# Kernel tuning notes

Hardware: AMD Instinct MI355X
Metric: run time of the kernel (lower is better)

Reference implementation:

```python
"""Hybrid bidirectional encoder trunk (DEPTH layers) applied to two request batches with the same weights.

Inputs : x_prompt (BATCH, SEQ, D_MODEL), x_sample (DEC_BATCH, DEC_SEQ, D_MODEL), then the weight arrays.
Outputs: (y_prompt (BATCH, SEQ, D_MODEL), y_sample (DEC_BATCH, DEC_SEQ, D_MODEL)).
Even layers: differential attention with ALiBi || 2-D neighbourhood attention with relative-position bias,
             one combined input projection and one output projection.
Odd layers : grouped-query attention with QK-norm and 2-D axial rotary positions.
Every layer: half-step SwiGLU FFN, token mixer, half-step SwiGLU FFN (macaron), block-final RMSNorm.
Tokens form a grid: row = t // GRID_W, column = t % GRID_W.
"""
import math
import jax, jax.numpy as jnp
from jax import lax
import numpy as np

D_MODEL = 1024
BATCH = 32
SEQ = 2048
DEPTH = 2
DEC_BATCH = 16
DEC_SEQ = 2048

GRID_W = 64
HEAD_DIM = 64
A_HEADS = D_MODEL // 256
A_V_DIM = 2 * HEAD_DIM
A_WIDTH = A_HEADS * A_V_DIM
B_HEADS = D_MODEL // 128
B_WIDTH = B_HEADS * HEAD_DIM
AB_IN = 3 * A_WIDTH + 3 * B_WIDTH
C_HEADS = D_MODEL // HEAD_DIM
C_KV_HEADS = C_HEADS // 4
C_GROUP = C_HEADS // C_KV_HEADS
C_IN = (C_HEADS + 2 * C_KV_HEADS) * HEAD_DIM
ROPE_AXIS_DIM = HEAD_DIM // 2
ROPE_THETA = 10000.0
NA_ROWS_MAX = 8
NA_COLS = 16
Q_BLOCK = 128
D_FF = 2816
NORM_EPS = 1e-6
N_EVEN = (DEPTH + 1) // 2
N_ODD = DEPTH // 2


def rms_norm(x, gain):
    xf = x.astype(jnp.float32)
    y = xf * lax.rsqrt(jnp.mean(xf * xf, axis=-1, keepdims=True) + NORM_EPS)
    return (y * gain.astype(jnp.float32)).astype(x.dtype)


def swiglu(x, w_gate, w_up, w_down):
    return (jax.nn.silu(x @ w_gate) * (x @ w_up)) @ w_down


def alibi_slopes(n_heads):
    return jnp.asarray(2.0 ** (-8.0 * np.arange(1, n_heads + 1) / n_heads), dtype=jnp.float32)


def diff_attention(q, k, v, lam):
    bsz, seq = q.shape[0], q.shape[1]
    nb = seq // Q_BLOCK
    scale = HEAD_DIM ** -0.5
    slopes = alibi_slopes(A_HEADS)
    key_pos = jnp.arange(seq)
    qb = jnp.moveaxis(q.reshape(bsz, nb, Q_BLOCK, A_HEADS, 2, HEAD_DIM), 1, 0)

    def one_block(args):
        q_blk, start = args
        s = jnp.einsum('bqhcd,bkhcd->cbhqk', q_blk, k, preferred_element_type=jnp.float32) * scale
        q_pos = start + jnp.arange(Q_BLOCK)
        dist = jnp.abs(q_pos[:, None] - key_pos[None, :]).astype(jnp.float32)
        s = s - slopes[:, None, None] * dist
        p = jax.nn.softmax(s, axis=-1)
        attn = p[0] - lam * p[1]
        return jnp.einsum('bhqk,bkhe->bqhe', attn.astype(v.dtype), v)

    starts = jnp.arange(nb) * Q_BLOCK
    out = lax.map(one_block, (qb, starts))
    return jnp.moveaxis(out, 0, 1).reshape(bsz, seq, A_HEADS, A_V_DIM)


def neighbourhood_attention(q, k, v, rpb):
    bsz, seq, n_heads, dh = q.shape
    rows = seq // GRID_W
    wr = min(NA_ROWS_MAX, rows)
    scale = dh ** -0.5
    qg = jnp.moveaxis(q.reshape(bsz, rows, GRID_W, n_heads, dh), 1, 0)
    kg = k.reshape(bsz, rows, GRID_W, n_heads, dh)
    vg = v.reshape(bsz, rows, GRID_W, n_heads, dh)
    r = jnp.arange(rows)
    row_idx = jnp.clip(r - wr // 2, 0, rows - wr)[:, None] + jnp.arange(wr)[None, :]
    c = jnp.arange(GRID_W)
    col_idx = jnp.clip(c - NA_COLS // 2, 0, GRID_W - NA_COLS)[:, None] + jnp.arange(NA_COLS)[None, :]
    dc_idx = col_idx - c[:, None] + (NA_COLS - 1)

    def one_row(args):
        q_row, rid, r0 = args
        k_nb = kg[:, rid][:, :, col_idx]
        v_nb = vg[:, rid][:, :, col_idx]
        s = jnp.einsum('bchd,brcwhd->bhcrw', q_row, k_nb, preferred_element_type=jnp.float32) * scale
        dr_idx = rid - r0 + (NA_ROWS_MAX - 1)
        bias = rpb[:, dr_idx][:, :, dc_idx]
        s = s + jnp.transpose(bias, (0, 2, 1, 3)).astype(jnp.float32)[None]
        p = jax.nn.softmax(s.reshape(bsz, n_heads, GRID_W, wr * NA_COLS), axis=-1).reshape(s.shape)
        return jnp.einsum('bhcrw,brcwhd->bchd', p.astype(v.dtype), v_nb)

    out = lax.map(one_row, (qg, row_idx, r))
    return jnp.moveaxis(out, 0, 1).reshape(bsz, seq, n_heads, dh)


def mixer_ab(h, w_in, w_out, a_q_norm, a_k_norm, a_lambda_q1, a_lambda_k1, a_lambda_q2, a_lambda_k2,
             a_sub_norm, b_q_norm, b_k_norm, b_rpb, lambda_init):
    bsz, seq, _ = h.shape
    proj = h @ w_in
    aq, ak, av, bq, bk, bv = jnp.split(
        proj, [A_WIDTH, 2 * A_WIDTH, 3 * A_WIDTH, 3 * A_WIDTH + B_WIDTH, 3 * A_WIDTH + 2 * B_WIDTH], axis=-1)
    aq = rms_norm(aq.reshape(bsz, seq, A_HEADS, 2, HEAD_DIM), a_q_norm)
    ak = rms_norm(ak.reshape(bsz, seq, A_HEADS, 2, HEAD_DIM), a_k_norm)
    av = av.reshape(bsz, seq, A_HEADS, A_V_DIM)
    lam = (jnp.exp(jnp.sum(a_lambda_q1.astype(jnp.float32) * a_lambda_k1.astype(jnp.float32)))
           - jnp.exp(jnp.sum(a_lambda_q2.astype(jnp.float32) * a_lambda_k2.astype(jnp.float32)))
           + lambda_init)
    a_out = diff_attention(aq, ak, av, lam)
    a_out = rms_norm(a_out, a_sub_norm) * (1.0 - lambda_init)
    bq = rms_norm(bq.reshape(bsz, seq, B_HEADS, HEAD_DIM), b_q_norm)
    bk = rms_norm(bk.reshape(bsz, seq, B_HEADS, HEAD_DIM), b_k_norm)
    bv = bv.reshape(bsz, seq, B_HEADS, HEAD_DIM)
    b_out = neighbourhood_attention(bq, bk, bv, b_rpb)
    merged = jnp.concatenate([a_out.reshape(bsz, seq, A_WIDTH), b_out.reshape(bsz, seq, B_WIDTH)], axis=-1)
    return merged @ w_out


def axial_rope_angles(seq_len):
    t = jnp.arange(seq_len)
    inv_freq = ROPE_THETA ** (-jnp.arange(0, ROPE_AXIS_DIM, 2, dtype=jnp.float32) / ROPE_AXIS_DIM)
    ang_row = (t // GRID_W).astype(jnp.float32)[:, None] * inv_freq[None, :]
    ang_col = (t % GRID_W).astype(jnp.float32)[:, None] * inv_freq[None, :]
    return ang_row, ang_col


def rotate(x, ang):
    xf = x.astype(jnp.float32)
    half = xf.shape[-1] // 2
    x1, x2 = xf[..., :half], xf[..., half:]
    cos = jnp.cos(ang)[None, :, None, :]
    sin = jnp.sin(ang)[None, :, None, :]
    return jnp.concatenate([x1 * cos - x2 * sin, x2 * cos + x1 * sin], axis=-1).astype(x.dtype)


def apply_axial_rope(x, ang_row, ang_col):
    return jnp.concatenate([rotate(x[..., :ROPE_AXIS_DIM], ang_row),
                            rotate(x[..., ROPE_AXIS_DIM:], ang_col)], axis=-1)


def gqa_attention(q, k, v):
    bsz, seq = q.shape[0], q.shape[1]
    nb = seq // Q_BLOCK
    scale = HEAD_DIM ** -0.5
    qb = jnp.moveaxis(q.reshape(bsz, nb, Q_BLOCK, C_KV_HEADS, C_GROUP, HEAD_DIM), 1, 0)

    def one_block(q_blk):
        s = jnp.einsum('bqkgd,bskd->bkgqs', q_blk, k, preferred_element_type=jnp.float32) * scale
        p = jax.nn.softmax(s, axis=-1)
        return jnp.einsum('bkgqs,bskd->bqkgd', p.astype(v.dtype), v)

    out = lax.map(one_block, qb)
    return jnp.moveaxis(out, 0, 1).reshape(bsz, seq, C_HEADS * HEAD_DIM)


def mixer_c(h, w_in, w_out, q_norm, k_norm):
    bsz, seq, _ = h.shape
    proj = h @ w_in
    q, k, v = jnp.split(proj, [C_HEADS * HEAD_DIM, (C_HEADS + C_KV_HEADS) * HEAD_DIM], axis=-1)
    q = rms_norm(q.reshape(bsz, seq, C_HEADS, HEAD_DIM), q_norm)
    k = rms_norm(k.reshape(bsz, seq, C_KV_HEADS, HEAD_DIM), k_norm)
    v = v.reshape(bsz, seq, C_KV_HEADS, HEAD_DIM)
    ang_row, ang_col = axial_rope_angles(seq)
    q = apply_axial_rope(q, ang_row, ang_col)
    k = apply_axial_rope(k, ang_row, ang_col)
    return gqa_attention(q, k, v) @ w_out


def trunk(x, ffn1_norm, ffn1_w_gate, ffn1_w_up, ffn1_w_down, mix_norm,
          ab_w_in, ab_w_out, a_q_norm, a_k_norm, a_lambda_q1, a_lambda_k1, a_lambda_q2, a_lambda_k2,
          a_sub_norm, b_q_norm, b_k_norm, b_rpb, c_w_in, c_w_out, c_q_norm, c_k_norm,
          ffn2_norm, ffn2_w_gate, ffn2_w_up, ffn2_w_down, final_norm):
    for layer in range(DEPTH):
        x = x + 0.5 * swiglu(rms_norm(x, ffn1_norm[layer]), ffn1_w_gate[layer], ffn1_w_up[layer], ffn1_w_down[layer])
        h = rms_norm(x, mix_norm[layer])
        i = layer // 2
        if layer % 2 == 0:
            lambda_init = 0.8 - 0.6 * math.exp(-0.3 * layer)
            x = x + mixer_ab(h, ab_w_in[i], ab_w_out[i], a_q_norm[i], a_k_norm[i],
                             a_lambda_q1[i], a_lambda_k1[i], a_lambda_q2[i], a_lambda_k2[i],
                             a_sub_norm[i], b_q_norm[i], b_k_norm[i], b_rpb[i], lambda_init)
        else:
            x = x + mixer_c(h, c_w_in[i], c_w_out[i], c_q_norm[i], c_k_norm[i])
        x = x + 0.5 * swiglu(rms_norm(x, ffn2_norm[layer]), ffn2_w_gate[layer], ffn2_w_up[layer], ffn2_w_down[layer])
        x = rms_norm(x, final_norm[layer])
    return x


def setup_inputs(seed: int = 0) -> dict:
    key = jax.random.key(seed)
    keys = jax.random.split(key, 32)

    def nrm(i, shape, scale):
        return scale * jax.random.normal(keys[i], shape, jnp.float32)

    def gain(i, shape):
        return 1.0 + 0.02 * jax.random.normal(keys[i], shape, jnp.float32)

    return {
        'x_prompt': nrm(0, (BATCH, SEQ, D_MODEL), 1.0),
        'x_sample': nrm(1, (DEC_BATCH, DEC_SEQ, D_MODEL), 1.0),
        'ffn1_norm': gain(2, (DEPTH, D_MODEL)),
        'ffn1_w_gate': nrm(3, (DEPTH, D_MODEL, D_FF), D_MODEL ** -0.5),
        'ffn1_w_up': nrm(4, (DEPTH, D_MODEL, D_FF), D_MODEL ** -0.5),
        'ffn1_w_down': nrm(5, (DEPTH, D_FF, D_MODEL), D_FF ** -0.5),
        'mix_norm': gain(6, (DEPTH, D_MODEL)),
        'ab_w_in': nrm(7, (N_EVEN, D_MODEL, AB_IN), D_MODEL ** -0.5),
        'ab_w_out': nrm(8, (N_EVEN, A_WIDTH + B_WIDTH, D_MODEL), (A_WIDTH + B_WIDTH) ** -0.5),
        'a_q_norm': gain(9, (N_EVEN, HEAD_DIM)),
        'a_k_norm': gain(10, (N_EVEN, HEAD_DIM)),
        'a_lambda_q1': nrm(11, (N_EVEN, HEAD_DIM), 0.1),
        'a_lambda_k1': nrm(12, (N_EVEN, HEAD_DIM), 0.1),
        'a_lambda_q2': nrm(13, (N_EVEN, HEAD_DIM), 0.1),
        'a_lambda_k2': nrm(14, (N_EVEN, HEAD_DIM), 0.1),
        'a_sub_norm': gain(15, (N_EVEN, A_V_DIM)),
        'b_q_norm': gain(16, (N_EVEN, HEAD_DIM)),
        'b_k_norm': gain(17, (N_EVEN, HEAD_DIM)),
        'b_rpb': nrm(18, (N_EVEN, B_HEADS, 2 * NA_ROWS_MAX - 1, 2 * NA_COLS - 1), 0.1),
        'c_w_in': nrm(19, (N_ODD, D_MODEL, C_IN), D_MODEL ** -0.5),
        'c_w_out': nrm(20, (N_ODD, C_HEADS * HEAD_DIM, D_MODEL), (C_HEADS * HEAD_DIM) ** -0.5),
        'c_q_norm': gain(21, (N_ODD, HEAD_DIM)),
        'c_k_norm': gain(22, (N_ODD, HEAD_DIM)),
        'ffn2_norm': gain(23, (DEPTH, D_MODEL)),
        'ffn2_w_gate': nrm(24, (DEPTH, D_MODEL, D_FF), D_MODEL ** -0.5),
        'ffn2_w_up': nrm(25, (DEPTH, D_MODEL, D_FF), D_MODEL ** -0.5),
        'ffn2_w_down': nrm(26, (DEPTH, D_FF, D_MODEL), D_FF ** -0.5),
        'final_norm': gain(27, (DEPTH, D_MODEL)),
    }


def reference(x_prompt, x_sample, ffn1_norm, ffn1_w_gate, ffn1_w_up, ffn1_w_down, mix_norm,
              ab_w_in, ab_w_out, a_q_norm, a_k_norm, a_lambda_q1, a_lambda_k1, a_lambda_q2, a_lambda_k2,
              a_sub_norm, b_q_norm, b_k_norm, b_rpb, c_w_in, c_w_out, c_q_norm, c_k_norm,
              ffn2_norm, ffn2_w_gate, ffn2_w_up, ffn2_w_down, final_norm):
    weights = (ffn1_norm, ffn1_w_gate, ffn1_w_up, ffn1_w_down, mix_norm,
               ab_w_in, ab_w_out, a_q_norm, a_k_norm, a_lambda_q1, a_lambda_k1, a_lambda_q2, a_lambda_k2,
               a_sub_norm, b_q_norm, b_k_norm, b_rpb, c_w_in, c_w_out, c_q_norm, c_k_norm,
               ffn2_norm, ffn2_w_gate, ffn2_w_up, ffn2_w_down, final_norm)
    y_prompt = trunk(x_prompt, *weights)
    y_sample = trunk(x_sample, *weights)
    return (y_prompt, y_sample)
```

## Files before the change

### kernel.hip

```cpp
#include <hip/hip_runtime.h>
#include <cstdio>
#include <cstdint>
#include <cmath>
namespace pg8 {
#define PG8_LAS __attribute__((address_space(3)))
typedef unsigned short bf16_t;
typedef short bf16x8 __attribute__((ext_vector_type(8)));
typedef float f32x4 __attribute__((ext_vector_type(4)));
typedef unsigned u32x4 __attribute__((ext_vector_type(4)));
constexpr int BM = 256, BK = 64, HALF = 128, HTB = HALF * BK * 2  , STAGE_BYTES = 8 * HTB, NXCD = 8, WGM = 8;

__host__ __device__ __forceinline__ int lds_byte(int r, int c) { const int st = (r >> 4) * 2 + (c >> 5), rr = r & 15, cc = c & 31, ob = rr * 64 + cc * 2; return st * 1024 + (ob ^ (((ob >> 9) & 1) << 5)); }
__host__ __device__ __forceinline__ void stage_rc(int b, int& R, int& C) { const int st = b / 1024, sb = b % 1024, swz = sb ^ (((sb >> 9) & 1) << 5); R = (st >> 1) * 16 + swz / 64; C = (st & 1) * 32 + (swz % 64) / 2; }
__host__ __device__ __forceinline__ int perm32(int rho) { const int n = rho >> 4, i = rho & 15; return 8 * (i >> 2) + 4 * n + (i & 3); }

struct Unit { int pm, pn; };
struct Gemm { const bf16_t* A; const bf16_t* Bt; int M, N, K; };

struct StaticOrder {
    int nM, nN, nwg, G, c;
    __host__ __device__ void init(int M, int N, int G_, int c_) { nM = M / BM; nN = N / BM; nwg = nM * nN; G = G_; c = c_; }
    __host__ __device__ bool next(int i, Unit& u) const {
        const long L = (long)i * G + c; if (L >= nwg) return false;
        int wgid = (int)L; { const int q = nwg / NXCD, r = nwg % NXCD, xcd = wgid % NXCD, off = wgid / NXCD; wgid = (xcd < r ? xcd * (q + 1) : r * (q + 1) + (xcd - r) * q) + off; }
        const int nig = WGM * nN, gid = wgid / nig, fm = gid * WGM, gsz = (nM - fm) < WGM ? (nM - fm) : WGM;
        u.pm = fm + ((wgid % nig) % gsz); u.pn = (wgid % nig) / gsz; return true;
    }
    __device__ __forceinline__ void a_ready(const Unit&) const {}
    __device__ __forceinline__ void done(const Unit&) const {}
};

__device__ __forceinline__ unsigned cvt_pk_bf16(float lo, float hi) { unsigned r; asm volatile("v_cvt_pk_bf16_f32 %0, %1, %2" : "=v"(r) : "v"(lo), "v"(hi)); return r; }
typedef float f32x2 __attribute__((ext_vector_type(2)));
__device__ __forceinline__ f32x2 gelu_pk(f32x2 v) {
    const f32x2 av = __builtin_elementwise_abs(v), d = av * 0.2316418882f + 1.0f;
    f32x2 t; t.x = __builtin_amdgcn_rcpf(d.x); t.y = __builtin_amdgcn_rcpf(d.y);
    f32x2 q = t * 0.5307027145f + (-0.7265760135f); q = q * t + 0.7107068705f; q = q * t + (-0.142248368f); q = q * t + 0.127414796f; q = q * t;
    const f32x2 s = (v * v) * (-0.72134752044f);
    f32x2 e; e.x = __builtin_amdgcn_exp2f(s.x); e.y = __builtin_amdgcn_exp2f(s.y);
    const f32x2 m = v * (q * e), r = v - m;
    f32x2 o; o.x = v.x < 0.f ? m.x : r.x; o.y = v.y < 0.f ? m.y : r.y; return o;
}

template <int ACT  > struct EpiBf16 {
    static constexpr bool PERM = true, AFTER_DRAIN = false; static_assert(ACT == 0 || ACT == 1, "EpiBf16: ACT is 0 (none) or 1 (gelu_pk)");
    bf16_t* O; int ldc; const float* bias; int split_cols; size_t split_stride; float scale0;
    __device__ __forceinline__ void operator()(const f32x4 (&acc)[2][2][4][2], const Unit& u, int wr, int wc, int fr, int fq) const {
        const int row0 = u.pm * BM + wr * 64 + fr; int colt = u.pn * BM; bf16_t* base = O;
        float sc = 1.f; if (split_cols) { const int t = colt / split_cols; base += (size_t)t * split_stride; colt -= t * split_cols; if (t == 0) sc = scale0; }
        const int col0 = colt + wc * 32 + 8 * fq, bcol0 = u.pn * BM + wc * 32 + 8 * fq;
        f32x4 bv[2][2];
#pragma unroll
        for (int bj = 0; bj < 2; ++bj)
#pragma unroll
            for (int n = 0; n < 2; ++n) bv[bj][n] = bias ? *(const f32x4*)(bias + bcol0 + bj * HALF + 4 * n) : (f32x4){0.f, 0.f, 0.f, 0.f};
#pragma unroll
        for (int ai = 0; ai < 2; ++ai)
#pragma unroll
            for (int m = 0; m < 4; ++m) { bf16_t* rowp = base + (size_t)(row0 + ai * HALF + m * 16) * ldc + col0;
#pragma unroll
                for (int bj = 0; bj < 2; ++bj) { f32x4 v0 = acc[ai][bj][m][0] + bv[bj][0], v1 = acc[ai][bj][m][1] + bv[bj][1];
                    if (ACT == 1) { f32x2 a = gelu_pk((f32x2){v0[0], v0[1]}), b = gelu_pk((f32x2){v0[2], v0[3]}), c = gelu_pk((f32x2){v1[0], v1[1]}), d = gelu_pk((f32x2){v1[2], v1[3]});
                        v0 = (f32x4){a.x, a.y, b.x, b.y}; v1 = (f32x4){c.x, c.y, d.x, d.y}; }
                    v0 = v0 * sc; v1 = v1 * sc; u32x4 w; w.x = cvt_pk_bf16(v0[0], v0[1]); w.y = cvt_pk_bf16(v0[2], v0[3]); w.z = cvt_pk_bf16(v1[0], v1[1]); w.w = cvt_pk_bf16(v1[2], v1[3]);
                    *(u32x4*)(rowp + bj * HALF) = w; } }
    }
};

struct EpiSwiglu {
    static constexpr bool PERM = true, AFTER_DRAIN = false;
    bf16_t* H; int ldh;
    __device__ __forceinline__ void operator()(const f32x4 (&acc)[2][2][4][2], const Unit& u, int wr, int wc, int fr, int fq) const {
        const int row0 = u.pm * BM + wr * 64 + fr; const int col0 = u.pn * HALF + wc * 32 + 8 * fq;
#pragma unroll
        for (int ai = 0; ai < 2; ++ai)
#pragma unroll
            for (int m = 0; m < 4; ++m) { bf16_t* rowp = H + (size_t)(row0 + ai * HALF + m * 16) * ldh + col0;
                float hv[8];
#pragma unroll
                for (int n = 0; n < 2; ++n)
#pragma unroll
                    for (int e = 0; e < 4; ++e) { const float g = acc[ai][0][m][n][e], up = acc[ai][1][m][n][e];
                        const float sg = __builtin_amdgcn_rcpf(1.0f + __builtin_amdgcn_exp2f(-1.4426950408889634f * g));
                        hv[n * 4 + e] = g * sg * up; }
                u32x4 w; w.x = cvt_pk_bf16(hv[0], hv[1]); w.y = cvt_pk_bf16(hv[2], hv[3]); w.z = cvt_pk_bf16(hv[4], hv[5]); w.w = cvt_pk_bf16(hv[6], hv[7]);
                *(u32x4*)rowp = w; }
    }
};
struct EpiRes {
    static constexpr bool PERM = true, AFTER_DRAIN = false;
    float* X; int ldc; float alpha;
    __device__ __forceinline__ void operator()(const f32x4 (&acc)[2][2][4][2], const Unit& u, int wr, int wc, int fr, int fq) const {
        const int row0 = u.pm * BM + wr * 64 + fr; const int col0 = u.pn * BM + wc * 32 + 8 * fq;
#pragma unroll
        for (int ai = 0; ai < 2; ++ai)
#pragma unroll
            for (int m = 0; m < 4; ++m) { float* rowp = X + (size_t)(row0 + ai * HALF + m * 16) * ldc + col0;
#pragma unroll
                for (int bj = 0; bj < 2; ++bj) { f32x4 a = *(const f32x4*)(rowp + bj * HALF), b = *(const f32x4*)(rowp + bj * HALF + 4);
                    a += acc[ai][bj][m][0] * alpha; b += acc[ai][bj][m][1] * alpha;
                    *(f32x4*)(rowp + bj * HALF) = a; *(f32x4*)(rowp + bj * HALF + 4) = b; } }
    }
};
template <class Epi, class Sched, bool ALIGN_EPI = false, bool SP2 = false>
__device__ __forceinline__ void gemm_phase(PG8_LAS unsigned char* lds, const Gemm g, const Sched& S, const Epi& E) {
    int tid_ = threadIdx.x; asm volatile("" : "+v"(tid_));
    const int tid = tid_, wid = __builtin_amdgcn_readfirstlane(tid >> 6), lane = tid & 63, wr = wid >> 2, wc = wid & 3, fr = lane & 15, fq = lane >> 4;
    const int K = g.K, nt = K / BK;
    unsigned voffA[2], voffB[2];
#pragma unroll
    for (int i = 0; i < 2; ++i) { int R, C; stage_rc(tid * 16 + i * 8192, R, C); const int Rb = Epi::PERM ? ((R & ~31) + perm32(R & 31)) : R;
        voffA[i] = (unsigned)(R * K + C) * 2u; voffB[i] = (unsigned)(Rb * K + C) * 2u; }
    const size_t kstep = (size_t)(BK * 2);
    const size_t hstep = (size_t)HALF * K * 2;
    const size_t tstep = 2 * hstep;
    const unsigned ldsw = (unsigned)wid * 1024u;
    const int aoff = lds_byte(wr * 64 + fr, fq * 8), boff = lds_byte(wc * 32 + fr, fq * 8);
#define PG8_SA(b, h) (((b) * 2 + (h)) * HTB)
#define PG8_SB(b, h) ((4 + (b) * 2 + (h)) * HTB)
#define PG8_STAGE(bufoff, gbase, voff) do { _Pragma("unroll") for (int _i = 0; _i < 2; ++_i) \
        __builtin_amdgcn_global_load_lds((const unsigned*)((const char*)(gbase) + (voff)[_i]), (PG8_LAS unsigned*)(lds + (bufoff) + ldsw + _i * 8192), 16, 0, 0); } while (0)
#define PG8_LDA(dst, b, h) do { _Pragma("unroll") for (int m = 0; m < 4; ++m) _Pragma("unroll") for (int k = 0; k < 2; ++k) dst[m][k] = *(const PG8_LAS bf16x8*)(lds + PG8_SA(b, h) + aoff + m * 2048 + k * 1024); } while (0)
#define PG8_LDB(dst, b, h) do { _Pragma("unroll") for (int n = 0; n < 2; ++n) _Pragma("unroll") for (int k = 0; k < 2; ++k) dst[n][k] = *(const PG8_LAS bf16x8*)(lds + PG8_SB(b, h) + boff + n * 2048 + k * 1024); } while (0)
#define PG8_MMA(ai, bj, At, Bt) do { __builtin_amdgcn_s_setprio(1); _Pragma("unroll") for (int m = 0; m < 4; ++m) _Pragma("unroll") for (int n = 0; n < 2; ++n) _Pragma("unroll") for (int k = 0; k < 2; ++k) \
        acc[ai][bj][m][n] = __builtin_amdgcn_mfma_f32_16x16x32_bf16(Bt[n][k], At[m][k], acc[ai][bj][m][n], 0, 0, 0); __builtin_amdgcn_s_setprio(0); } while (0)
#define PG8_WAIT_V(n) asm volatile("s_waitcnt vmcnt(" #n ")" ::: "memory")
#define PG8_WAIT_L(n) asm volatile("s_waitcnt lgkmcnt(" #n ")" ::: "memory")
#define PG8_BAR __builtin_amdgcn_s_barrier()
#define PG8_SCHED __builtin_amdgcn_sched_barrier(0)
    Unit cur, nxt; int ui = 0;
    if (!S.next(0, cur)) return;
    f32x4 acc[2][2][4][2];
#pragma unroll
    for (int a = 0; a < 2; ++a)
#pragma unroll
        for (int b = 0; b < 2; ++b)
#pragma unroll
            for (int m = 0; m < 4; ++m)
#pragma unroll
                for (int n = 0; n < 2; ++n) acc[a][b][m][n] = (f32x4){0.f, 0.f, 0.f, 0.f};
    bf16x8 At[4][2], B0[2][2], B1[2][2];
    const char* cA = (const char*)g.A + (size_t)cur.pm * tstep; const char* cB = (const char*)g.Bt + (size_t)cur.pn * tstep;
    S.a_ready(cur);
    if constexpr (SP2) {
        PG8_STAGE(PG8_SB(0, 0), cB, voffB); PG8_STAGE(PG8_SB(0, 1), cB + hstep, voffB); PG8_STAGE(PG8_SA(0, 0), cA, voffA); PG8_STAGE(PG8_SA(0, 1), cA + hstep, voffA);
        if (wr == 1) PG8_BAR;
        PG8_WAIT_V(2); PG8_BAR;
        PG8_STAGE(PG8_SB(1, 0), cB + kstep, voffB); PG8_STAGE(PG8_SA(1, 0), cA + kstep, voffA); PG8_STAGE(PG8_SB(1, 1), cB + hstep + kstep, voffB);
        PG8_WAIT_V(6); PG8_BAR;
    } else {
        PG8_STAGE(PG8_SB(0, 0), cB, voffB); PG8_STAGE(PG8_SA(0, 0), cA, voffA); PG8_STAGE(PG8_SB(0, 1), cB + hstep, voffB); PG8_STAGE(PG8_SA(0, 1), cA + hstep, voffA);
        if (wr == 1) PG8_BAR;
        PG8_WAIT_V(4); PG8_BAR;
        PG8_STAGE(PG8_SB(1, 0), cB + kstep, voffB); PG8_STAGE(PG8_SA(1, 0), cA + kstep, voffA); PG8_STAGE(PG8_SB(1, 1), cB + hstep + kstep, voffB);
        PG8_WAIT_V(6); PG8_BAR;
    }
    for (;;) {
        const bool has_next = S.next(ui + 1, nxt);
        const char* nA = has_next ? (const char*)g.A + (size_t)nxt.pm * tstep : cA; const char* nB = has_next ? (const char*)g.Bt + (size_t)nxt.pn * tstep : cB;
        for (int t = 0; t < nt; t += 2) {
            const bool last = (t == nt - 2);
            const char* a1 = cA + (size_t)(t + 1) * kstep;
            const char* a2 = last ? nA : cA + (size_t)(t + 2) * kstep; const char* b2 = last ? nB : cB + (size_t)(t + 2) * kstep;
            const char* a3 = a2 + kstep; const char* b3 = b2 + kstep;
            if (last && has_next) S.a_ready(nxt);
            if constexpr (SP2) {
            PG8_LDB(B0, 0, 0); PG8_LDB(B1, 0, 1); PG8_SCHED; PG8_LDA(At, 0, 0); PG8_STAGE(PG8_SA(1, 1), a1 + hstep, voffA);
            PG8_WAIT_V(8); PG8_WAIT_L(0); PG8_BAR; PG8_MMA(0, 0, At, B0); PG8_MMA(0, 1, At, B1); PG8_BAR; PG8_SCHED;
            PG8_LDA(At, 0, 1); PG8_STAGE(PG8_SB(0, 0), b2, voffB); PG8_STAGE(PG8_SB(0, 1), b2 + hstep, voffB); PG8_STAGE(PG8_SA(0, 0), a2, voffA);
            PG8_WAIT_V(8); PG8_WAIT_L(0); PG8_BAR; PG8_MMA(1, 0, At, B0); PG8_MMA(1, 1, At, B1); PG8_BAR; PG8_SCHED;
            PG8_LDB(B0, 1, 0); PG8_LDB(B1, 1, 1); PG8_SCHED; PG8_LDA(At, 1, 0); PG8_STAGE(PG8_SA(0, 1), a2 + hstep, voffA);
            PG8_WAIT_V(8); PG8_WAIT_L(0); PG8_BAR; PG8_MMA(0, 0, At, B0); PG8_MMA(0, 1, At, B1); PG8_BAR; PG8_SCHED;
            PG8_LDA(At, 1, 1); PG8_STAGE(PG8_SB(1, 0), b3, voffB); PG8_STAGE(PG8_SB(1, 1), b3 + hstep, voffB); PG8_STAGE(PG8_SA(1, 0), a3, voffA);
            PG8_WAIT_V(8); PG8_WAIT_L(0); PG8_BAR; PG8_MMA(1, 0, At, B0); PG8_MMA(1, 1, At, B1); PG8_BAR; PG8_SCHED;
            } else {
            PG8_LDB(B0, 0, 0); PG8_SCHED; PG8_LDA(At, 0, 0); PG8_STAGE(PG8_SA(1, 1), a1 + hstep, voffA);
            PG8_WAIT_L(8); PG8_BAR; PG8_WAIT_L(0); PG8_MMA(0, 0, At, B0); PG8_BAR; PG8_SCHED;
            PG8_LDB(B1, 0, 1); PG8_STAGE(PG8_SB(0, 0), b2, voffB);
            PG8_BAR; PG8_WAIT_L(0); PG8_MMA(0, 1, At, B1); PG8_BAR;
            PG8_LDA(At, 0, 1); PG8_STAGE(PG8_SA(0, 0), a2, voffA);
            PG8_BAR; PG8_WAIT_L(0); PG8_MMA(1, 0, At, B0); PG8_BAR; PG8_SCHED;
            PG8_STAGE(PG8_SB(0, 1), b2 + hstep, voffB);
            PG8_WAIT_V(6); PG8_BAR; PG8_MMA(1, 1, At, B1); PG8_BAR;
            PG8_LDB(B0, 1, 0); PG8_SCHED; PG8_LDA(At, 1, 0); PG8_STAGE(PG8_SA(0, 1), a2 + hstep, voffA);
            PG8_WAIT_L(8); PG8_BAR; PG8_WAIT_L(0); PG8_MMA(0, 0, At, B0); PG8_BAR; PG8_SCHED;
            PG8_LDB(B1, 1, 1); PG8_STAGE(PG8_SB(1, 0), b3, voffB);
            PG8_BAR; PG8_WAIT_L(0); PG8_MMA(0, 1, At, B1); PG8_BAR;
            PG8_LDA(At, 1, 1); PG8_STAGE(PG8_SA(1, 0), a3, voffA);
            PG8_BAR; PG8_WAIT_L(0); PG8_MMA(1, 0, At, B0); PG8_BAR; PG8_SCHED;
            PG8_STAGE(PG8_SB(1, 1), b3 + hstep, voffB);
            PG8_WAIT_V(6); PG8_BAR; PG8_MMA(1, 1, At, B1); PG8_BAR;
            }
        }
        if constexpr (ALIGN_EPI) { if (wr == 0) PG8_BAR; }
        if constexpr (!Epi::AFTER_DRAIN) { E(acc, cur, wr, wc, fr, fq); S.done(cur); }
        if (!has_next) break;
#pragma unroll
        for (int a = 0; a < 2; ++a)
#pragma unroll
            for (int b = 0; b < 2; ++b)
#pragma unroll
                for (int m = 0; m < 4; ++m)
#pragma unroll
                    for (int n = 0; n < 2; ++n) acc[a][b][m][n] = (f32x4){0.f, 0.f, 0.f, 0.f};
        cur = nxt; cA = nA; cB = nB; ++ui;
        if constexpr (ALIGN_EPI) { if (wr == 1) PG8_BAR; }
    }
    PG8_WAIT_V(0);
    if constexpr (!ALIGN_EPI) { if (wr == 0) PG8_BAR; }
    PG8_BAR;
    if constexpr (Epi::AFTER_DRAIN) { E.fused(acc, cur, wr, wc, fr, fq, lds, wid, lane); S.done(cur); }
#undef PG8_SA
#undef PG8_SB
#undef PG8_STAGE
#undef PG8_LDA
#undef PG8_LDB
#undef PG8_MMA
#undef PG8_WAIT_V
#undef PG8_WAIT_L
#undef PG8_BAR
#undef PG8_SCHED
}
}
#define N_LAUNCH_MODE 0

#include <hip/hip_cooperative_groups.h>
namespace cg = cooperative_groups;

#define LAS __attribute__((address_space(3)))
typedef unsigned short bf16;
typedef float f32x4 __attribute__((ext_vector_type(4)));
typedef float f32x16 __attribute__((ext_vector_type(16)));
typedef short bf16x8 __attribute__((ext_vector_type(8)));
typedef short s16x4 __attribute__((ext_vector_type(4)));
typedef short v4i16_t __attribute__((ext_vector_type(4)));
typedef unsigned u32x4 __attribute__((ext_vector_type(4)));
typedef unsigned u32x2 __attribute__((ext_vector_type(2)));
typedef float f32x2_t __attribute__((ext_vector_type(2)));
typedef __bf16 bf16x2_t __attribute__((ext_vector_type(2)));

constexpr int NTOK = 98304, NPROMPT = 65536, DM = 1024, DFF = 2816, SEQ = 2048, NBATCH = 48;
constexpr int LD0 = 3072, LD1 = 1536;
constexpr float EPS = 1e-6f, L2E = 1.4426950408889634f;
constexpr float QSCALE = 0.125f * L2E;
constexpr int NWAVES = 8, NTHREADS = 512;
constexpr int LDS_BYTES = 147456;
constexpr int NPHASES = 23;

constexpr size_t MiB = 1u << 20;
constexpr size_t SZ_GU = (size_t)2 * DFF * DM * 2, SZ_D = (size_t)DM * DFF * 2, SZ_FFN = SZ_GU + SZ_D;
constexpr size_t WS_FFN = 0;
constexpr size_t WS_ABIN = 4 * SZ_FFN, WS_ABOUT = WS_ABIN + (size_t)LD0 * DM * 2, WS_CIN = WS_ABOUT + (size_t)DM * DM * 2, WS_COUT = WS_CIN + (size_t)LD1 * DM * 2;
constexpr size_t WS_WEND = WS_COUT + (size_t)DM * DM * 2;
constexpr size_t WS_XN = 96 * MiB;
constexpr size_t WS_BIG = 288 * MiB;
constexpr size_t WS_STASH = 864 * MiB;
constexpr size_t WS_END = 928 * MiB;
static_assert(WS_WEND <= WS_XN && WS_XN + (size_t)NTOK * DM * 2 <= WS_BIG && WS_BIG + (size_t)NTOK * LD0 * 2 <= WS_END, "d_ws map");

struct Args { const float* in[28]; float* out; unsigned char* ws; int lo, hi, grid, pad; };
__device__ __forceinline__ int opaque_bid() { int b = blockIdx.x; asm volatile("" : "+s"(b)); return b; }
typedef const __attribute__((address_space(4))) Args* KArgs;
__device__ __forceinline__ KArgs kargs() { KArgs p = (KArgs)__builtin_amdgcn_kernarg_segment_ptr(); asm volatile("" : "+s"(p)); return p; }
#define inp(a_, i_) (kargs()->in[(i_)])
#define WSP (kargs()->ws)

__device__ __forceinline__ float wave_sum(float v) {
#pragma unroll
    for (int o = 1; o < 64; o <<= 1) v += __shfl_xor(v, o);
    return v;
}
__device__ __forceinline__ unsigned cvtpk(float lo, float hi) { f32x2_t v = {lo, hi}; bf16x2_t b = __builtin_convertvector(v, bf16x2_t); return __builtin_bit_cast(unsigned, b); }
__device__ __forceinline__ float bf2f(unsigned short h) { return __uint_as_float((unsigned)h << 16); }
__device__ __forceinline__ int clampi(int v, int lo, int hi) { return v < lo ? lo : (v > hi ? hi : v); }

__device__ __forceinline__ void tr_item(const float* W, int K, int N, bf16* WT, int mode, LAS float* scr, int item, int lane) {
    const int nblk = N / 32, kb = item / nblk, nb = item % nblk, k0 = 64 * kb, n0 = 32 * nb;
    const int drow0 = (mode == 0) ? n0 : ((n0 >> 7) * 256 + (n0 & 127) + (mode == 2 ? 128 : 0));
#pragma unroll 8
    for (int i = 0; i < 32; ++i) { const int kk = 2 * i + (lane >> 5); scr[kk * 33 + (lane & 31)] = W[(size_t)(k0 + kk) * N + n0 + (lane & 31)]; }
    asm volatile("s_waitcnt lgkmcnt(0)" ::: "memory");
    const int c = lane & 7;
#pragma unroll
    for (int j = 0; j < 4; ++j) { const int n = (lane >> 3) + 8 * j; const LAS float* s = scr + (8 * c) * 33 + n;
        u32x4 o; o.x = cvtpk(s[0 * 33], s[1 * 33]); o.y = cvtpk(s[2 * 33], s[3 * 33]); o.z = cvtpk(s[4 * 33], s[5 * 33]); o.w = cvtpk(s[6 * 33], s[7 * 33]);
        *(u32x4*)(WT + (size_t)(drow0 + n) * K + k0 + 8 * c) = o; }
    asm volatile("s_waitcnt lgkmcnt(0)" ::: "memory");
}

__device__ __forceinline__ void convert_weights(const Args& a, LAS unsigned char* lds, int gw, int ngw, int wave, int lane) {
    LAS float* scr = (LAS float*)(lds + wave * 16384);
    constexpr int I_F = (DM / 64) * (DFF / 32);
    constexpr int I_FFN = 4 * 3 * I_F;
    constexpr int I_ABIN = (DM / 64) * (LD0 / 32), I_SQ = (DM / 64) * (DM / 32), I_CIN = (DM / 64) * (LD1 / 32);
    constexpr int NITEMS = I_FFN + I_ABIN + I_SQ + I_CIN + I_SQ;
    for (int it = gw; it < NITEMS; it += ngw) {
        if (it < I_FFN) {
            const int i = it / (3 * I_F), r = it % (3 * I_F), which = r / I_F, item = r % I_F, l = i >> 1, f = i & 1;
            bf16* gu = (bf16*)(WSP + WS_FFN + (size_t)i * SZ_FFN); bf16* dn = (bf16*)(WSP + WS_FFN + (size_t)i * SZ_FFN + SZ_GU);
            const size_t woff = (size_t)l * DM * DFF;
            if (which == 0)      tr_item(inp(a, f ? 24 : 3) + woff, DM, DFF, gu, 1, scr, item, lane);
            else if (which == 1) tr_item(inp(a, f ? 25 : 4) + woff, DM, DFF, gu, 2, scr, item, lane);
            else                 tr_item(inp(a, f ? 26 : 5) + woff, DFF, DM, dn, 0, scr, item, lane);
            continue;
        }
        int r = it - I_FFN;
        if (r < I_ABIN) { tr_item(inp(a, 7), DM, LD0, (bf16*)(WSP + WS_ABIN), 0, scr, r, lane); continue; } r -= I_ABIN;
        if (r < I_SQ) { tr_item(inp(a, 8), DM, DM, (bf16*)(WSP + WS_ABOUT), 0, scr, r, lane); continue; } r -= I_SQ;
        if (r < I_CIN) { tr_item(inp(a, 19), DM, LD1, (bf16*)(WSP + WS_CIN), 0, scr, r, lane); continue; } r -= I_CIN;
        tr_item(inp(a, 20), DM, DM, (bf16*)(WSP + WS_COUT), 0, scr, r, lane);
    }
}

__device__ __forceinline__ void norm_phase(const float* xp, const float* xs, const float* g1, const float* g2, float* of32, bf16* obf, int mode, int gw, int ngw, int lane) {
    f32x4 ga[4], gb[4];
#pragma unroll
    for (int j = 0; j < 4; ++j) { ga[j] = *(const f32x4*)(g1 + 4 * lane + 256 * j); gb[j] = (mode == 2) ? *(const f32x4*)(g2 + 4 * lane + 256 * j) : (f32x4){0.f, 0.f, 0.f, 0.f}; }
    for (int m = gw; m < NTOK; m += ngw) {
        const float* xrow = (mode == 1 && m >= NPROMPT) ? xs + (size_t)(m - NPROMPT) * DM : xp + (size_t)m * DM;
        f32x4 v[4]; float ss = 0.f;
#pragma unroll
        for (int j = 0; j < 4; ++j) { v[j] = *(const f32x4*)(xrow + 4 * lane + 256 * j); ss += (v[j].x * v[j].x + v[j].y * v[j].y) + (v[j].z * v[j].z + v[j].w * v[j].w); }
        const float rstd = 1.0f / sqrtf(wave_sum(ss) * (1.0f / DM) + EPS);
        f32x4 y[4];
#pragma unroll
        for (int j = 0; j < 4; ++j) y[j] = v[j] * rstd * ga[j];
        if (mode == 1) {
#pragma unroll
            for (int j = 0; j < 4; ++j) *(f32x4*)(of32 + (size_t)m * DM + 4 * lane + 256 * j) = v[j];
        }
        if (mode >= 2) {
#pragma unroll
            for (int j = 0; j < 4; ++j) *(f32x4*)(of32 + (size_t)m * DM + 4 * lane + 256 * j) = y[j];
        }
        if (mode == 2) {
            float s2 = 0.f;
#pragma unroll
            for (int j = 0; j < 4; ++j) s2 += (y[j].x * y[j].x + y[j].y * y[j].y) + (y[j].z * y[j].z + y[j].w * y[j].w);
            const float r2 = 1.0f / sqrtf(wave_sum(s2) * (1.0f / DM) + EPS);
#pragma unroll
            for (int j = 0; j < 4; ++j) y[j] = y[j] * r2 * gb[j];
        }
        if (mode != 3) {
#pragma unroll
            for (int j = 0; j < 4; ++j) { u32x2 w; w.x = cvtpk(y[j].x, y[j].y); w.y = cvtpk(y[j].z, y[j].w); *(u32x2*)(obf + (size_t)m * DM + 4 * lane + 256 * j) = w; }
        }
    }
}

__device__ __forceinline__ void qknorm_phase(const Args& a, int layer, bf16* qkv, int gtid, int gthreads, int lane) {
    const int cpr = layer == 0 ? 256 : 160, ld = layer == 0 ? LD0 : LD1;
    const long total = (long)NTOK * cpr;
    const int l8 = lane & 7;
    for (long idx = gtid; idx < total; idx += gthreads) {
        const int m = (int)(idx / cpr), ch = (int)(idx % cpr);
        int col; const float* g; bool isq;
        if (layer == 0) { col = ch < 128 ? ch * 8 : 1536 + (ch - 128) * 8;
            if (col < 512) { g = inp(a, 9); isq = true; } else if (col < 1024) { g = inp(a, 10); isq = false; } else if (col < 2048) { g = inp(a, 16); isq = true; } else { g = inp(a, 17); isq = false; } }
        else { col = ch * 8; if (col < 1024) { g = inp(a, 21); isq = true; } else { g = inp(a, 22); isq = false; } }
        bf16* p = qkv + (size_t)m * ld + col;
        const u32x4 raw = *(const u32x4*)p;
        float x[8];
#pragma unroll
        for (int j = 0; j < 4; ++j) { x[2 * j] = __uint_as_float(raw[j] << 16); x[2 * j + 1] = __uint_as_float(raw[j] & 0xffff0000u); }
        float ss = 0.f;
#pragma unroll
        for (int j = 0; j < 8; ++j) ss += x[j] * x[j];
        ss += __shfl_xor(ss, 1); ss += __shfl_xor(ss, 2); ss += __shfl_xor(ss, 4);
        const float rstd = 1.0f / sqrtf(ss * (1.0f / 64.0f) + EPS);
        const f32x4 g0 = *(const f32x4*)(g + l8 * 8), g1v = *(const f32x4*)(g + l8 * 8 + 4);
        x[0] *= rstd * g0.x; x[1] *= rstd * g0.y; x[2] *= rstd * g0.z; x[3] *= rstd * g0.w;
        x[4] *= rstd * g1v.x; x[5] *= rstd * g1v.y; x[6] *= rstd * g1v.z; x[7] *= rstd * g1v.w;
        if (layer == 1) {
            const int t = m & (SEQ - 1);
            const float pos = (float)((l8 >> 2) ? (t & 63) : (t >> 6));
            const bool second = (l8 >> 1) & 1;
#pragma unroll
            for (int j = 0; j < 8; ++j) {
                const int i = (l8 & 1) * 8 + j;
                const float invf = __builtin_amdgcn_exp2f(-(float)i * (13.287712379549449f / 16.0f));
                const float ang = pos * invf;
                const float cs = __cosf(ang), sn = __sinf(ang);
                const float other = __shfl_xor(x[j], 2);
                x[j] = second ? (x[j] * cs + other * sn) : (x[j] * cs - other * sn);
            }
        }
        const float sc = isq ? QSCALE : 1.0f;
        u32x4 w; w.x = cvtpk(x[0] * sc, x[1] * sc); w.y = cvtpk(x[2] * sc, x[3] * sc); w.z = cvtpk(x[4] * sc, x[5] * sc); w.w = cvtpk(x[6] * sc, x[7] * sc);
        *(u32x4*)p = w;
    }
}

__device__ __forceinline__ int crow(int r, int hi) { return (r & 3) + 8 * (r >> 2) + 4 * hi; }
__device__ __forceinline__ s16x4 vtr(const LAS unsigned char* p) { return __builtin_bit_cast(s16x4, __builtin_amdgcn_ds_read_tr16_b64_v4i16((LAS v4i16_t*)p)); }
#define MFMA32(a, b, c) __builtin_amdgcn_mfma_f32_32x32x16_bf16((a), (b), (c), 0, 0, 0)

struct ModNone {
    __device__ __forceinline__ bool active(int) const { return true; }
    __device__ __forceinline__ void apply(f32x16&, f32x16&, int) const {}
};
struct ModAlibi {
    float slope; int qpos, hi;
    __device__ __forceinline__ bool active(int) const { return true; }
    __device__ __forceinline__ void apply(f32x16& p0, f32x16& p1, int t) const {
        const float base = (float)(qpos - t * 64 - 4 * hi);
#pragma unroll
        for (int r = 0; r < 16; ++r) { const float off = (float)((r & 3) + 8 * (r >> 2));
            p0[r] -= slope * fabsf(base - off); p1[r] -= slope * fabsf(base - (off + 32.0f)); }
    }
};
struct ModNA {
    const float* rpb_h; int r, c, cs, rs, lo, hi;
    __device__ __forceinline__ bool active(int t) const { const int rid = lo + t; return rid >= rs && rid < rs + 8; }
    __device__ __forceinline__ void apply(f32x16& p0, f32x16& p1, int t) const {
        const float* brow = rpb_h + (lo + t - r + 7) * 31;
#pragma unroll
        for (int q = 0; q < 16; ++q) { const int kc = 4 * hi + (q & 3) + 8 * (q >> 2);
            { const int idx = clampi(kc - c + 15, 0, 30); const float bias = brow[idx] * L2E; p0[q] = ((unsigned)(kc - cs) < 16u) ? p0[q] + bias : -INFINITY; }
            { const int k2 = kc + 32; const int idx = clampi(k2 - c + 15, 0, 30); const float bias = brow[idx] * L2E; p1[q] = ((unsigned)(k2 - cs) < 16u) ? p1[q] + bias : -INFINITY; } }
    }
};

template <int DV, class Mod>
__device__ __forceinline__ void attn_loop(LAS unsigned char* lds, const bf16* Kg, const bf16* Vg, int ld, int nt,
                                          const bf16x8 (&qr)[4], f32x16 (&o)[DV / 32], float& m, float& l, const Mod& mod, int tid, int lane, int r32, int hi) {
    constexpr int KROW = 144, VROW = DV * 2 + 64, VOFF = 64 * KROW;
    const int lkv = tid >> 3, lch = tid & 7;
    const bf16* kp = Kg + (size_t)lkv * ld + lch * 8;
    const bf16* vp = Vg + (size_t)lkv * ld + lch * 8;
    u32x4 kreg = *(const u32x4*)kp, vreg0 = *(const u32x4*)vp, vreg1 = (u32x4){0u, 0u, 0u, 0u};
    if (DV == 128) vreg1 = *(const u32x4*)(vp + 64);
    LAS unsigned char* kdst = lds + lkv * KROW + lch * 16;
    LAS unsigned char* vdst = lds + VOFF + lkv * VROW + lch * 16;
    const LAS unsigned char* kfr = lds + r32 * KROW + hi * 16;
    const LAS unsigned char* vfr = lds + VOFF + (4 * hi + ((lane & 15) >> 2)) * VROW + (16 * ((lane >> 4) & 1) + 4 * (lane & 3)) * 2;
    for (int t = 0; t < nt; ++t) {
        __syncthreads();
        *(LAS u32x4*)kdst = kreg; *(LAS u32x4*)vdst = vreg0; if (DV == 128) *(LAS u32x4*)(vdst + 128) = vreg1;
        __syncthreads();
        if (t + 1 < nt) { const size_t adv = (size_t)(t + 1) * 64 * ld; kreg = *(const u32x4*)(kp + adv); vreg0 = *(const u32x4*)(vp + adv); if (DV == 128) vreg1 = *(const u32x4*)(vp + adv + 64); }
        if (mod.active(t)) {
            f32x16 p0 = {}, p1 = {};
#pragma unroll
            for (int d0 = 0; d0 < 4; ++d0) {
                const bf16x8 k0 = *(const LAS bf16x8*)(kfr + d0 * 32), k1 = *(const LAS bf16x8*)(kfr + 32 * KROW + d0 * 32);
                p0 = MFMA32(k0, qr[d0], p0); p1 = MFMA32(k1, qr[d0], p1);
            }
            mod.apply(p0, p1, t);
            float mx = fmaxf(p0[0], p1[0]);
#pragma unroll
            for (int r = 1; r < 16; ++r) mx = fmaxf(mx, fmaxf(p0[r], p1[r]));
            mx = fmaxf(mx, __shfl_xor(mx, 32));
            const float mn = fmaxf(m, mx), al = __builtin_amdgcn_exp2f(m - mn);
            m = mn;
            float rs = 0.f;
#pragma unroll
            for (int r = 0; r < 16; ++r) { p0[r] = __builtin_amdgcn_exp2f(p0[r] - mn); p1[r] = __builtin_amdgcn_exp2f(p1[r] - mn); rs += p0[r] + p1[r]; }
            l = l * al + rs;
#pragma unroll
            for (int db = 0; db < DV / 32; ++db) o[db] *= al;
            bf16x8 pa[4];
            { u32x4 w;
              w.x = cvtpk(p0[0], p0[1]); w.y = cvtpk(p0[2], p0[3]); w.z = cvtpk(p0[4], p0[5]); w.w = cvtpk(p0[6], p0[7]); pa[0] = __builtin_bit_cast(bf16x8, w);
              w.x = cvtpk(p0[8], p0[9]); w.y = cvtpk(p0[10], p0[11]); w.z = cvtpk(p0[12], p0[13]); w.w = cvtpk(p0[14], p0[15]); pa[1] = __builtin_bit_cast(bf16x8, w);
              w.x = cvtpk(p1[0], p1[1]); w.y = cvtpk(p1[2], p1[3]); w.z = cvtpk(p1[4], p1[5]); w.w = cvtpk(p1[6], p1[7]); pa[2] = __builtin_bit_cast(bf16x8, w);
              w.x = cvtpk(p1[8], p1[9]); w.y = cvtpk(p1[10], p1[11]); w.z = cvtpk(p1[12], p1[13]); w.w = cvtpk(p1[14], p1[15]); pa[3] = __builtin_bit_cast(bf16x8, w); }
#pragma unroll
            for (int db = 0; db < DV / 32; ++db)
#pragma unroll
                for (int c = 0; c < 4; ++c) {
                    const s16x4 lo4 = vtr(vfr + (16 * c) * VROW + db * 64), hi4 = vtr(vfr + (16 * c + 8) * VROW + db * 64);
                    const bf16x8 vf = (bf16x8){lo4[0], lo4[1], lo4[2], lo4[3], hi4[0], hi4[1], hi4[2], hi4[3]};
                    o[db] = MFMA32(vf, pa[c], o[db]);
                    if (DV == 128 && c == 3) __builtin_amdgcn_sched_barrier(0);
                }
        }
    }
}

__device__ __forceinline__ void load_q(bf16x8 (&qr)[4], const bf16* qrow, int hi) {
#pragma unroll
    for (int d0 = 0; d0 < 4; ++d0) qr[d0] = *(const bf16x8*)(qrow + d0 * 16 + hi * 8);
}
__device__ __forceinline__ void store_o32(bf16* dst  , const f32x16& v, int hi) {
#pragma unroll
    for (int g = 0; g < 4; ++g) { u32x2 w; w.x = cvtpk(v[4 * g], v[4 * g + 1]); w.y = cvtpk(v[4 * g + 2], v[4 * g + 3]); *(u32x2*)(dst + 8 * g + 4 * hi) = w; }
}

__device__ __forceinline__ void gqa_unit(LAS unsigned char* lds, const bf16* qkv, bf16* O, int b, int head, int qb, int tid, int wid, int lane) {
    asm volatile("" : "+v"(tid));
    lane = tid & 63; const int r32 = lane & 31, hi = lane >> 5;
    const size_t tok0 = (size_t)b * SEQ, qtok = tok0 + qb * 256 + wid * 32 + r32;
    bf16x8 qr[4]; load_q(qr, qkv + qtok * LD1 + head * 64, hi);
    const bf16* Kg = qkv + tok0 * LD1 + 1024 + (head >> 2) * 64;
    f32x16 o[2]; o[0] = (f32x16){}; o[1] = (f32x16){};
    float m = -1e30f, l = 0.f;
    ModNone mod;
    attn_loop<64, ModNone>(lds, Kg, Kg + 256, LD1, SEQ / 64, qr, o, m, l, mod, tid, lane, r32, hi);
    const float inv = 1.0f / (l + __shfl_xor(l, 32));
    bf16* orow = O + qtok * DM + head * 64;
    store_o32(orow, o[0] * inv, hi); store_o32(orow + 32, o[1] * inv, hi);
}

__device__ __forceinline__ void na_unit(LAS unsigned char* lds, const bf16* qkv, bf16* O, const float* rpb, int b, int h, int g, int tid, int wid, int lane) {
    asm volatile("" : "+v"(tid));
    lane = tid & 63; const int r32 = lane & 31, hi = lane >> 5;
    const int r = 4 * g + (wid >> 1), c = 32 * (wid & 1) + r32;
    const size_t tok0 = (size_t)b * SEQ, qtok = tok0 + r * 64 + c;
    const int lo = clampi(4 * g - 4, 0, 24), hirow = clampi(4 * g - 1, 0, 24) + 7;
    bf16x8 qr[4]; load_q(qr, qkv + qtok * LD0 + 1536 + h * 64, hi);
    const bf16* Kg = qkv + (tok0 + (size_t)lo * 64) * LD0 + 2048 + h * 64;
    f32x16 o[2]; o[0] = (f32x16){}; o[1] = (f32x16){};
    float m = -1e30f, l = 0.f;
    ModNA mod; mod.rpb_h = rpb + h * 15 * 31; mod.r = r; mod.c = c; mod.cs = clampi(c - 8, 0, 48); mod.rs = clampi(r - 4, 0, 24); mod.lo = lo; mod.hi = hi;
    attn_loop<64, ModNA>(lds, Kg, Kg + 512, LD0, hirow - lo + 1, qr, o, m, l, mod, tid, lane, r32, hi);
    const float inv = 1.0f / (l + __shfl_xor(l, 32));
    bf16* orow = O + qtok * DM + 512 + h * 64;
    store_o32(orow, o[0] * inv, hi); store_o32(orow + 32, o[1] * inv, hi);
}

__device__ __forceinline__ void diff_unit(LAS unsigned char* lds, const bf16* qkv, bf16* O, float* stash  , const float* subg, float lam, float post, int b, int h, int qb, int tid, int wid, int lane) {
    asm volatile("" : "+v"(tid));
    lane = tid & 63; const int r32 = lane & 31, hi = lane >> 5;
    const int qpos = qb * 256 + wid * 32 + r32;
    const size_t tok0 = (size_t)b * SEQ, qtok = tok0 + qpos;
    ModAlibi mod; mod.slope = __builtin_amdgcn_exp2f(-2.0f * (float)(h + 1)) * L2E; mod.qpos = qpos; mod.hi = hi;
    const bf16* Vg = qkv + tok0 * LD0 + 1024 + h * 128;
#pragma unroll 1
    for (int c = 0; c < 2; ++c) {
        bf16x8 qr[4]; load_q(qr, qkv + qtok * LD0 + h * 128 + c * 64, hi);
        const bf16* Kg = qkv + tok0 * LD0 + 512 + h * 128 + c * 64;
        f32x16 o[4];
#pragma unroll
        for (int db = 0; db < 4; ++db) o[db] = (f32x16){};
        float m = -1e30f, l = 0.f;
        attn_loop<128, ModAlibi>(lds, Kg, Vg, LD0, SEQ / 64, qr, o, m, l, mod, tid, lane, r32, hi);
        const float coef = (c == 0 ? 1.0f : -lam) / (l + __shfl_xor(l, 32));
        f32x4* st = (f32x4*)(stash + (size_t)tid * 64);
        if (c == 0) {
#pragma unroll
            for (int db = 0; db < 4; ++db)
#pragma unroll
                for (int g = 0; g < 4; ++g) st[db * 4 + g] = (f32x4){o[db][4 * g], o[db][4 * g + 1], o[db][4 * g + 2], o[db][4 * g + 3]} * coef;
        } else {
            float ss = 0.f;
#pragma unroll
            for (int db = 0; db < 4; ++db)
#pragma unroll
                for (int g = 0; g < 4; ++g) { const f32x4 p = st[db * 4 + g];
#pragma unroll
                    for (int e = 0; e < 4; ++e) { o[db][4 * g + e] = p[e] + o[db][4 * g + e] * coef; ss += o[db][4 * g + e] * o[db][4 * g + e]; } }
            ss += __shfl_xor(ss, 32);
            const float rstd = post / sqrtf(ss * (1.0f / 128.0f) + EPS);
            bf16* orow = O + qtok * DM + h * 128;
#pragma unroll
            for (int db = 0; db < 4; ++db) {
                f32x16 v = o[db];
#pragma unroll
                for (int g = 0; g < 4; ++g) { const f32x4 gg = *(const f32x4*)(subg + 32 * db + 8 * g + 4 * hi);
                    v[4 * g] *= rstd * gg.x; v[4 * g + 1] *= rstd * gg.y; v[4 * g + 2] *= rstd * gg.z; v[4 * g + 3] *= rstd * gg.w; }
                store_o32(orow + 32 * db, v, hi);
            }
        }
    }
}

__global__ void __launch_bounds__(NTHREADS, 2) trunk_fwd(Args a) {
    extern __shared__ __attribute__((aligned(16))) unsigned char lds_raw[];
    LAS unsigned char* lds = (LAS unsigned char*)lds_raw;
#define G (kargs()->grid)
#define bid (opaque_bid())
#define gw (bid * NWAVES + wave)
#define ngw (G * NWAVES)
#define X (kargs()->out)
#define XN ((bf16*)(WSP + WS_XN))
#define BIG ((bf16*)(WSP + WS_BIG))

    for (int ph = kargs()->lo; ph < kargs()->hi; ++ph) {
        int tid_ = threadIdx.x; asm volatile("" : "+v"(tid_));
        const int tid = tid_, lane = tid & 63, wave = __builtin_amdgcn_readfirstlane(tid >> 6);
        if (ph == 0) {
            convert_weights(a, lds, gw, ngw, wave, lane);
            norm_phase(inp(a, 0), inp(a, 1), inp(a, 2), nullptr, X, XN, 1, gw, ngw, lane);
        } else {
            const int L = (ph - 1) / 11, s = (ph - 1) % 11;
            if (s == 0 || s == 8) {
                const int i = 2 * L + (s == 8);
                pg8::Gemm g{XN, (const bf16*)(WSP + WS_FFN + (size_t)i * SZ_FFN), NTOK, 2 * DFF, DM};
                pg8::StaticOrder S; S.init(NTOK, 2 * DFF, G, bid);
                pg8::EpiSwiglu E{BIG, DFF};
#ifndef NO_SWIGLU
                pg8::gemm_phase<pg8::EpiSwiglu, pg8::StaticOrder, true, true>(lds, g, S, E);
#endif
            } else if (s == 1 || s == 9) {
                const int i = 2 * L + (s == 9);
                pg8::Gemm g{BIG, (const bf16*)(WSP + WS_FFN + (size_t)i * SZ_FFN + SZ_GU), NTOK, DM, DFF};
                pg8::StaticOrder S; S.init(NTOK, DM, G, bid);
                pg8::EpiRes E{X, DM, 0.5f};
#ifndef NO_RES
                pg8::gemm_phase<pg8::EpiRes, pg8::StaticOrder, true, true>(lds, g, S, E);
#endif
            } else if (s == 6) {
                pg8::Gemm g{XN, (const bf16*)(WSP + (L == 0 ? WS_ABOUT : WS_COUT)), NTOK, DM, DM};
                pg8::StaticOrder S; S.init(NTOK, DM, G, bid);
                pg8::EpiRes E{X, DM, 1.0f};
#ifndef NO_RES2
                pg8::gemm_phase<pg8::EpiRes, pg8::StaticOrder, true, true>(lds, g, S, E);
#endif
            } else if (s == 3 && L == 0) {
                pg8::Gemm g{XN, (const bf16*)(WSP + WS_ABIN), NTOK, LD0, DM};
                pg8::StaticOrder S; S.init(NTOK, LD0, G, bid);
                pg8::EpiBf16<0> E{BIG, LD0, nullptr, 0, 0, 1.0f};
#ifndef NO_QKV
                pg8::gemm_phase<pg8::EpiBf16<0>, pg8::StaticOrder, true, true>(lds, g, S, E);
#endif
            } else if (s == 3) {
                pg8::Gemm g{XN, (const bf16*)(WSP + WS_CIN), NTOK, LD1, DM};
                pg8::StaticOrder S; S.init(NTOK, LD1, G, bid);
                pg8::EpiBf16<0> E{BIG, LD1, nullptr, 0, 0, 1.0f};
#ifndef NO_QKV2
                pg8::gemm_phase<pg8::EpiBf16<0>, pg8::StaticOrder, true, true>(lds, g, S, E);
#endif
            } else if (s == 2) {
                norm_phase(X, nullptr, inp(a, 6) + L * DM, nullptr, nullptr, XN, 0, gw, ngw, lane);
            } else if (s == 7) {
                norm_phase(X, nullptr, inp(a, 23) + L * DM, nullptr, nullptr, XN, 0, gw, ngw, lane);
            } else if (s == 10) {
                if (L == 0) norm_phase(X, nullptr, inp(a, 27), inp(a, 2) + DM, X, XN, 2, gw, ngw, lane);
                else        norm_phase(X, nullptr, inp(a, 27) + DM, nullptr, X, nullptr, 3, gw, ngw, lane);
            } else if (s == 4) {
                qknorm_phase(a, L, BIG, bid * NTHREADS + tid, G * NTHREADS, lane);
            } else {
                if (L == 0) {
                    const float d1 = wave_sum(inp(a, 11)[lane] * inp(a, 12)[lane]), d2 = wave_sum(inp(a, 13)[lane] * inp(a, 14)[lane]);
                    const float lambda_init = 0.2f;
                    const float lam = __expf(d1) - __expf(d2) + lambda_init;
                    for (int u = bid; u < 1536 + 3072; u += G) {
                        if (u < 1536) {
#ifndef NO_DIFF
 diff_unit(lds, BIG, XN, (float*)(WSP + WS_STASH) + (size_t)bid * 64 * NTHREADS, inp(a, 15), lam, 1.0f - lambda_init, u >> 5, (u >> 3) & 3, u & 7, tid, wave, lane);
#endif
 }
                        else { const int v = u - 1536;
#ifndef NO_NA
 na_unit(lds, BIG, XN, inp(a, 18), v >> 6, (v >> 3) & 7, v & 7, tid, wave, lane);
#endif
 }
                    }
                } else {
                    for (int u = bid; u < NBATCH * 16 * 8; u += G) {
#ifndef NO_GQA
 gqa_unit(lds, BIG, XN, u >> 7, (u >> 3) & 15, u & 7, tid, wave, lane);
#endif
 }
                }
            }
        }
        if (ph + 1 < kargs()->hi) cg::this_grid().sync();
    }
}

#undef G
#undef bid
#undef gw
#undef ngw
#undef X
#undef XN
#undef BIG
#ifndef N_LAUNCH_MODE
#define N_LAUNCH_MODE 0
#endif
extern "C" void kernel_launch(void* const* d_in, const int* in_sizes, int n_in, void* d_out, int out_size, void* d_ws, size_t ws_size, hipStream_t stream) {
    static int grid = 0;
    if (grid == 0) {
        if (n_in != 28 || out_size != NTOK * DM || ws_size < WS_END) { fprintf(stderr, "kernel_launch: unexpected shapes (n_in %d out %d ws %zu)\n", n_in, out_size, ws_size); grid = -1; return; }
        int dev = 0, cus = 0, per_cu = 0;
        if (hipGetDevice(&dev) != hipSuccess || hipDeviceGetAttribute(&cus, hipDeviceAttributeMultiprocessorCount, dev) != hipSuccess) { grid = -1; return; }
        if (hipFuncSetAttribute((const void*)trunk_fwd, hipFuncAttributeMaxDynamicSharedMemorySize, LDS_BYTES) != hipSuccess) { fprintf(stderr, "kernel_launch: hipFuncSetAttribute failed\n"); grid = -1; return; }
        if (hipOccupancyMaxActiveBlocksPerMultiprocessor(&per_cu, (const void*)trunk_fwd, NTHREADS, LDS_BYTES) != hipSuccess || per_cu < 1) { fprintf(stderr, "kernel_launch: occupancy query says %d\n", per_cu); per_cu = 1; }
        (void)hipGetLastError();
        grid = cus * 1;
    }
    if (grid < 0) return;
    Args a{};
    for (int i = 0; i < 28; ++i) a.in[i] = (const float*)d_in[i];
    a.out = (float*)d_out; a.ws = (unsigned char*)d_ws; a.grid = grid;
#if N_LAUNCH_MODE == 1
    for (int ph = 0; ph < NPHASES; ++ph) { a.lo = ph; a.hi = ph + 1; hipLaunchKernelGGL(trunk_fwd, dim3(grid), dim3(NTHREADS), LDS_BYTES, stream, a); }
#else
    a.lo = 0; a.hi = NPHASES;
    void* args[] = {&a};
    hipError_t e = hipLaunchCooperativeKernel((const void*)trunk_fwd, dim3(grid), dim3(NTHREADS), args, LDS_BYTES, stream);
    if (e != hipSuccess) fprintf(stderr, "kernel_launch: cooperative launch failed: %s (grid %d)\n", hipGetErrorString(e), grid);
#endif
}
```

Measured before the change: 12.43 ms.

## Fold RMSNorms into GEMM epilogues and use fixed-max attention softmax

Removes the standalone RMSNorm phases, cutting 23 grid-synced phases to 18. Norm gains are folded into the transposed weights, per-row sum-of-squares are accumulated with atomics in the residual GEMM epilogues, and rstd is applied in the following GEMM's epilogue. Attention drops the online running max and uses a precomputed bound from the QK-norm gains, and the K/V loads are restructured into a pipelined multi-slot LDS loop. This trades extra atomics and workspace, plus some overflow or precision risk from the fixed max, for fewer full-tensor passes and barriers.

Result: no change. 12.19 ms (-1.9%).

```diff
diff --git a/kernel.hip b/kernel.hip
--- a/kernel.hip
+++ b/kernel.hip
@@ -100,6 +100,80 @@
                 for (int bj = 0; bj < 2; ++bj) { f32x4 a = *(const f32x4*)(rowp + bj * HALF), b = *(const f32x4*)(rowp + bj * HALF + 4);
                     a += acc[ai][bj][m][0] * alpha; b += acc[ai][bj][m][1] * alpha;
                     *(f32x4*)(rowp + bj * HALF) = a; *(f32x4*)(rowp + bj * HALF + 4) = b; } }
+    }
+};
+
+__device__ __forceinline__ float row_rstd(const float* Sa, const float* Sb, int row) {
+    float r = 1.0f / sqrtf(Sa[row] * (1.0f / 1024.0f) + 1e-6f);
+    if (Sb) r *= 1.0f / sqrtf(r * r * Sb[row] * (1.0f / 1024.0f) + 1e-6f);
+    return r;
+}
+struct EpiSwiglu2 {
+    static constexpr bool PERM = true, AFTER_DRAIN = false;
+    bf16_t* H; int ldh; const float* Sa; const float* Sb;
+    __device__ __forceinline__ void operator()(const f32x4 (&acc)[2][2][4][2], const Unit& u, int wr, int wc, int fr, int fq) const {
+        const int row0 = u.pm * BM + wr * 64 + fr; const int col0 = u.pn * HALF + wc * 32 + 8 * fq;
+#pragma unroll
+        for (int ai = 0; ai < 2; ++ai)
+#pragma unroll
+            for (int m = 0; m < 4; ++m) { const int row = row0 + ai * HALF + m * 16; bf16_t* rowp = H + (size_t)row * ldh + col0;
+                const float rs = row_rstd(Sa, Sb, row);
+                float hv[8];
+#pragma unroll
+                for (int n = 0; n < 2; ++n)
+#pragma unroll
+                    for (int e = 0; e < 4; ++e) { const float g = acc[ai][0][m][n][e] * rs, up = acc[ai][1][m][n][e] * rs;
+                        const float sg = __builtin_amdgcn_rcpf(1.0f + __builtin_amdgcn_exp2f(-1.4426950408889634f * g));
+                        hv[n * 4 + e] = g * sg * up; }
+                u32x4 w; w.x = cvt_pk_bf16(hv[0], hv[1]); w.y = cvt_pk_bf16(hv[2], hv[3]); w.z = cvt_pk_bf16(hv[4], hv[5]); w.w = cvt_pk_bf16(hv[6], hv[7]);
+                *(u32x4*)rowp = w; }
+    }
+};
+struct EpiRow {
+    static constexpr bool PERM = true, AFTER_DRAIN = false;
+    bf16_t* O; int ldc; const float* Sa;
+    __device__ __forceinline__ void operator()(const f32x4 (&acc)[2][2][4][2], const Unit& u, int wr, int wc, int fr, int fq) const {
+        const int row0 = u.pm * BM + wr * 64 + fr; const int col0 = u.pn * BM + wc * 32 + 8 * fq;
+#pragma unroll
+        for (int ai = 0; ai < 2; ++ai)
+#pragma unroll
+            for (int m = 0; m < 4; ++m) { const int row = row0 + ai * HALF + m * 16; bf16_t* rowp = O + (size_t)row * ldc + col0;
+                const float rs = row_rstd(Sa, nullptr, row);
+#pragma unroll
+                for (int bj = 0; bj < 2; ++bj) { const f32x4 v0 = acc[ai][bj][m][0] * rs, v1 = acc[ai][bj][m][1] * rs;
+                    u32x4 w; w.x = cvt_pk_bf16(v0[0], v0[1]); w.y = cvt_pk_bf16(v0[2], v0[3]); w.z = cvt_pk_bf16(v1[0], v1[1]); w.w = cvt_pk_bf16(v1[2], v1[3]);
+                    *(u32x4*)(rowp + bj * HALF) = w; } }
+    }
+};
+struct EpiRes2 {
+    static constexpr bool PERM = true, AFTER_DRAIN = false;
+    float* xr; bf16_t* xb; float* S1; float* S2; const float* Sin; const float* gin; const float* gout; float alpha;
+    __device__ __forceinline__ void operator()(const f32x4 (&acc)[2][2][4][2], const Unit& u, int wr, int wc, int fr, int fq) const {
+        const int row0 = u.pm * BM + wr * 64 + fr; const int col0 = u.pn * BM + wc * 32 + 8 * fq;
+        f32x4 gi[2][2], go[2][2];
+#pragma unroll
+        for (int bj = 0; bj < 2; ++bj)
+#pragma unroll
+            for (int n = 0; n < 2; ++n) { gi[bj][n] = gin ? *(const f32x4*)(gin + col0 + bj * HALF + 4 * n) : (f32x4){1.f, 1.f, 1.f, 1.f};
+                                          go[bj][n] = gout ? *(const f32x4*)(gout + col0 + bj * HALF + 4 * n) : (f32x4){1.f, 1.f, 1.f, 1.f}; }
+#pragma unroll
+        for (int ai = 0; ai < 2; ++ai)
+#pragma unroll
+            for (int m = 0; m < 4; ++m) { const int row = row0 + ai * HALF + m * 16; float* rowp = xr + (size_t)row * 1024 + col0;
+                const float rsc = gin ? 1.0f / sqrtf(Sin[row] * (1.0f / 1024.0f) + 1e-6f) : 1.0f;
+                float s1 = 0.f, s2 = 0.f;
+#pragma unroll
+                for (int bj = 0; bj < 2; ++bj) { f32x4 a = *(const f32x4*)(rowp + bj * HALF), b = *(const f32x4*)(rowp + bj * HALF + 4);
+                    a = a * (gi[bj][0] * rsc) + acc[ai][bj][m][0] * alpha; b = b * (gi[bj][1] * rsc) + acc[ai][bj][m][1] * alpha;
+                    *(f32x4*)(rowp + bj * HALF) = a; *(f32x4*)(rowp + bj * HALF + 4) = b;
+                    s1 += (a[0] * a[0] + a[1] * a[1]) + (a[2] * a[2] + a[3] * a[3]) + (b[0] * b[0] + b[1] * b[1]) + (b[2] * b[2] + b[3] * b[3]);
+                    a = a * go[bj][0]; b = b * go[bj][1];
+                    s2 += (a[0] * a[0] + a[1] * a[1]) + (a[2] * a[2] + a[3] * a[3]) + (b[0] * b[0] + b[1] * b[1]) + (b[2] * b[2] + b[3] * b[3]);
+                    if (xb) { u32x4 w; w.x = cvt_pk_bf16(a[0], a[1]); w.y = cvt_pk_bf16(a[2], a[3]); w.z = cvt_pk_bf16(b[0], b[1]); w.w = cvt_pk_bf16(b[2], b[3]);
+                        *(u32x4*)(xb + (size_t)row * 1024 + col0 + bj * HALF) = w; } }
+                s1 += __shfl_xor(s1, 16); s1 += __shfl_xor(s1, 32); s2 += __shfl_xor(s2, 16); s2 += __shfl_xor(s2, 32);
+                if (fq == 0) { __hip_atomic_fetch_add(S1 + row, s1, __ATOMIC_RELAXED, __HIP_MEMORY_SCOPE_AGENT);
+                               if (S2) __hip_atomic_fetch_add(S2 + row, s2, __ATOMIC_RELAXED, __HIP_MEMORY_SCOPE_AGENT); } }
     }
 };
 template <class Epi, class Sched, bool ALIGN_EPI = false, bool SP2 = false>
@@ -245,7 +319,7 @@
 constexpr float QSCALE = 0.125f * L2E;
 constexpr int NWAVES = 8, NTHREADS = 512;
 constexpr int LDS_BYTES = 147456;
-constexpr int NPHASES = 23;
+constexpr int NPHASES = 18;
 
 constexpr size_t MiB = 1u << 20;
 constexpr size_t SZ_GU = (size_t)2 * DFF * DM * 2, SZ_D = (size_t)DM * DFF * 2, SZ_FFN = SZ_GU + SZ_D;
@@ -254,11 +328,13 @@
 constexpr size_t WS_WEND = WS_COUT + (size_t)DM * DM * 2;
 constexpr size_t WS_XN = 96 * MiB;
 constexpr size_t WS_BIG = 288 * MiB;
+constexpr size_t WS_S = 80 * MiB;
+constexpr size_t WS_XB2 = 832 * MiB;
 constexpr size_t WS_STASH = 864 * MiB;
-constexpr size_t WS_END = 928 * MiB;
-static_assert(WS_WEND <= WS_XN && WS_XN + (size_t)NTOK * DM * 2 <= WS_BIG && WS_BIG + (size_t)NTOK * LD0 * 2 <= WS_END, "d_ws map");
-
-struct Args { const float* in[28]; float* out; unsigned char* ws; int lo, hi, grid, pad; };
+constexpr size_t WS_END = 1024 * MiB;
+static_assert(WS_WEND <= WS_S && WS_S + 8 * (size_t)NTOK * 4 <= WS_XN && WS_BIG + (size_t)NTOK * DFF * 2 <= WS_XB2 && WS_XB2 + (size_t)NTOK * DM * 2 <= WS_END && WS_STASH + 256 * 64 * 512 * 4 <= WS_END && WS_XN + (size_t)NTOK * DM * 2 <= WS_BIG && WS_BIG + (size_t)NTOK * LD0 * 2 <= WS_END, "d_ws map");
+
+struct Args { const float* in[28]; float* out; unsigned char* ws; int lo, hi, grid, ascale; };
 __device__ __forceinline__ int opaque_bid() { int b = blockIdx.x; asm volatile("" : "+s"(b)); return b; }
 typedef const __attribute__((address_space(4))) Args* KArgs;
 __device__ __forceinline__ KArgs kargs() { KArgs p = (KArgs)__builtin_amdgcn_kernarg_segment_ptr(); asm volatile("" : "+s"(p)); return p; }
@@ -270,15 +346,21 @@
     for (int o = 1; o < 64; o <<= 1) v += __shfl_xor(v, o);
     return v;
 }
+__device__ __forceinline__ float wave_max(float v) {
+#pragma unroll
+    for (int o = 1; o < 64; o <<= 1) v = fmaxf(v, __shfl_xor(v, o));
+    return v;
+}
+__device__ __forceinline__ float uni(float v) { return __builtin_bit_cast(float, __builtin_amdgcn_readfirstlane(__builtin_bit_cast(int, v))); }
 __device__ __forceinline__ unsigned cvtpk(float lo, float hi) { f32x2_t v = {lo, hi}; bf16x2_t b = __builtin_convertvector(v, bf16x2_t); return __builtin_bit_cast(unsigned, b); }
 __device__ __forceinline__ float bf2f(unsigned short h) { return __uint_as_float((unsigned)h << 16); }
 __device__ __forceinline__ int clampi(int v, int lo, int hi) { return v < lo ? lo : (v > hi ? hi : v); }
 
-__device__ __forceinline__ void tr_item(const float* W, int K, int N, bf16* WT, int mode, LAS float* scr, int item, int lane) {
+__device__ __forceinline__ void tr_item(const float* W, int K, int N, bf16* WT, int mode, LAS float* scr, int item, int lane, const float* gk = nullptr) {
     const int nblk = N / 32, kb = item / nblk, nb = item % nblk, k0 = 64 * kb, n0 = 32 * nb;
     const int drow0 = (mode == 0) ? n0 : ((n0 >> 7) * 256 + (n0 & 127) + (mode == 2 ? 128 : 0));
 #pragma unroll 8
-    for (int i = 0; i < 32; ++i) { const int kk = 2 * i + (lane >> 5); scr[kk * 33 + (lane & 31)] = W[(size_t)(k0 + kk) * N + n0 + (lane & 31)]; }
+    for (int i = 0; i < 32; ++i) { const int kk = 2 * i + (lane >> 5); const float gg = gk ? gk[k0 + kk] : 1.0f; scr[kk * 33 + (lane & 31)] = W[(size_t)(k0 + kk) * N + n0 + (lane & 31)] * gg; }
     asm volatile("s_waitcnt lgkmcnt(0)" ::: "memory");
     const int c = lane & 7;
 #pragma unroll
@@ -299,32 +381,35 @@
             const int i = it / (3 * I_F), r = it % (3 * I_F), which = r / I_F, item = r % I_F, l = i >> 1, f = i & 1;
             bf16* gu = (bf16*)(WSP + WS_FFN + (size_t)i * SZ_FFN); bf16* dn = (bf16*)(WSP + WS_FFN + (size_t)i * SZ_FFN + SZ_GU);
             const size_t woff = (size_t)l * DM * DFF;
-            if (which == 0)      tr_item(inp(a, f ? 24 : 3) + woff, DM, DFF, gu, 1, scr, item, lane);
-            else if (which == 1) tr_item(inp(a, f ? 25 : 4) + woff, DM, DFF, gu, 2, scr, item, lane);
+            const float* gk = inp(a, f ? 23 : 2) + l * DM;
+            if (which == 0)      tr_item(inp(a, f ? 24 : 3) + woff, DM, DFF, gu, 1, scr, item, lane, gk);
+            else if (which == 1) tr_item(inp(a, f ? 25 : 4) + woff, DM, DFF, gu, 2, scr, item, lane, gk);
             else                 tr_item(inp(a, f ? 26 : 5) + woff, DFF, DM, dn, 0, scr, item, lane);
             continue;
         }
         int r = it - I_FFN;
-        if (r < I_ABIN) { tr_item(inp(a, 7), DM, LD0, (bf16*)(WSP + WS_ABIN), 0, scr, r, lane); continue; } r -= I_ABIN;
+        if (r < I_ABIN) { tr_item(inp(a, 7), DM, LD0, (bf16*)(WSP + WS_ABIN), 0, scr, r, lane, inp(a, 6)); continue; } r -= I_ABIN;
         if (r < I_SQ) { tr_item(inp(a, 8), DM, DM, (bf16*)(WSP + WS_ABOUT), 0, scr, r, lane); continue; } r -= I_SQ;
-        if (r < I_CIN) { tr_item(inp(a, 19), DM, LD1, (bf16*)(WSP + WS_CIN), 0, scr, r, lane); continue; } r -= I_CIN;
+        if (r < I_CIN) { tr_item(inp(a, 19), DM, LD1, (bf16*)(WSP + WS_CIN), 0, scr, r, lane, inp(a, 6) + DM); continue; } r -= I_CIN;
         tr_item(inp(a, 20), DM, DM, (bf16*)(WSP + WS_COUT), 0, scr, r, lane);
     }
 }
 
-__device__ __forceinline__ void norm_phase(const float* xp, const float* xs, const float* g1, const float* g2, float* of32, bf16* obf, int mode, int gw, int ngw, int lane) {
+__device__ __forceinline__ void norm_phase(const float* xp, const float* xs, const float* g1, const float* g2, float* of32, bf16* obf, int mode, int gw, int ngw, int lane, float* S0 = nullptr) {
     f32x4 ga[4], gb[4];
 #pragma unroll
-    for (int j = 0; j < 4; ++j) { ga[j] = *(const f32x4*)(g1 + 4 * lane + 256 * j); gb[j] = (mode == 2) ? *(const f32x4*)(g2 + 4 * lane + 256 * j) : (f32x4){0.f, 0.f, 0.f, 0.f}; }
+    for (int j = 0; j < 4; ++j) { ga[j] = (mode == 1) ? (f32x4){1.f, 1.f, 1.f, 1.f} : *(const f32x4*)(g1 + 4 * lane + 256 * j); gb[j] = (mode == 2) ? *(const f32x4*)(g2 + 4 * lane + 256 * j) : (f32x4){0.f, 0.f, 0.f, 0.f}; }
     for (int m = gw; m < NTOK; m += ngw) {
         const float* xrow = (mode == 1 && m >= NPROMPT) ? xs + (size_t)(m - NPROMPT) * DM : xp + (size_t)m * DM;
         f32x4 v[4]; float ss = 0.f;
 #pragma unroll
         for (int j = 0; j < 4; ++j) { v[j] = *(const f32x4*)(xrow + 4 * lane + 256 * j); ss += (v[j].x * v[j].x + v[j].y * v[j].y) + (v[j].z * v[j].z + v[j].w * v[j].w); }
-        const float rstd = 1.0f / sqrtf(wave_sum(ss) * (1.0f / DM) + EPS);
+        const float tot = wave_sum(ss);
+        const float rstd = 1.0f / sqrtf(tot * (1.0f / DM) + EPS);
         f32x4 y[4];
 #pragma unroll
-        for (int j = 0; j < 4; ++j) y[j] = v[j] * rstd * ga[j];
+        for (int j = 0; j < 4; ++j) y[j] = (mode == 1) ? v[j] : v[j] * rstd * ga[j];
+        if (mode == 1 && lane == 0) S0[m] = tot;
         if (mode == 1) {
 #pragma unroll
             for (int j = 0; j < 4; ++j) *(f32x4*)(of32 + (size_t)m * DM + 4 * lane + 256 * j) = v[j];
@@ -396,86 +481,102 @@
 #define MFMA32(a, b, c) __builtin_amdgcn_mfma_f32_32x32x16_bf16((a), (b), (c), 0, 0, 0)
 
 struct ModNone {
-    __device__ __forceinline__ bool active(int) const { return true; }
-    __device__ __forceinline__ void apply(f32x16&, f32x16&, int) const {}
+    float negM;
+    __device__ __forceinline__ void cinit(f32x16& c0, f32x16& c1, int) const {
+#pragma unroll
+        for (int r = 0; r < 16; ++r) { c0[r] = negM; c1[r] = negM; }
+    }
 };
 struct ModAlibi {
-    float slope; int qpos, hi;
-    __device__ __forceinline__ bool active(int) const { return true; }
-    __device__ __forceinline__ void apply(f32x16& p0, f32x16& p1, int t) const {
+    float negM, slope; int qpos, hi;
+    __device__ __forceinline__ void cinit(f32x16& c0, f32x16& c1, int t) const {
         const float base = (float)(qpos - t * 64 - 4 * hi);
 #pragma unroll
         for (int r = 0; r < 16; ++r) { const float off = (float)((r & 3) + 8 * (r >> 2));
-            p0[r] -= slope * fabsf(base - off); p1[r] -= slope * fabsf(base - (off + 32.0f)); }
+            c0[r] = negM - slope * fabsf(base - off); c1[r] = negM - slope * fabsf(base - (off + 32.0f)); }
     }
 };
 struct ModNA {
-    const float* rpb_h; int r, c, cs, rs, lo, hi;
-    __device__ __forceinline__ bool active(int t) const { const int rid = lo + t; return rid >= rs && rid < rs + 8; }
-    __device__ __forceinline__ void apply(f32x16& p0, f32x16& p1, int t) const {
-        const float* brow = rpb_h + (lo + t - r + 7) * 31;
+    const float* rpb_h; float negM; int r, c, cs, rs, lo, hi;
+    __device__ __forceinline__ void cinit(f32x16& c0, f32x16& c1, int t) const {
+        const int rid = lo + t; const bool rowok = rid >= rs && rid < rs + 8;
+        const float* brow = rpb_h + clampi(rid - r + 7, 0, 14) * 31;
 #pragma unroll
         for (int q = 0; q < 16; ++q) { const int kc = 4 * hi + (q & 3) + 8 * (q >> 2);
-            { const int idx = clampi(kc - c + 15, 0, 30); const float bias = brow[idx] * L2E; p0[q] = ((unsigned)(kc - cs) < 16u) ? p0[q] + bias : -INFINITY; }
-            { const int k2 = kc + 32; const int idx = clampi(k2 - c + 15, 0, 30); const float bias = brow[idx] * L2E; p1[q] = ((unsigned)(k2 - cs) < 16u) ? p1[q] + bias : -INFINITY; } }
-    }
-};
-
-template <int DV, class Mod>
+            { const int idx = clampi(kc - c + 15, 0, 30); const float bias = brow[idx] * L2E + negM; c0[q] = (rowok && (unsigned)(kc - cs) < 16u) ? bias : -INFINITY; }
+            { const int k2 = kc + 32; const int idx = clampi(k2 - c + 15, 0, 30); const float bias = brow[idx] * L2E + negM; c1[q] = (rowok && (unsigned)(k2 - cs) < 16u) ? bias : -INFINITY; } }
+    }
+};
+
+template <int DV, bool PIPE, class Mod, int VAR = 0>
 __device__ __forceinline__ void attn_loop(LAS unsigned char* lds, const bf16* Kg, const bf16* Vg, int ld, int nt,
-                                          const bf16x8 (&qr)[4], f32x16 (&o)[DV / 32], float& m, float& l, const Mod& mod, int tid, int lane, int r32, int hi) {
-    constexpr int KROW = 144, VROW = DV * 2 + 64, VOFF = 64 * KROW;
+                                          const bf16x8 (&qr)[4], f32x16 (&o)[DV / 32], float& l, const Mod& mod, int tid, int lane, int r32, int hi) {
+    constexpr int KROW = 144, VROW = DV * 2 + 64, KSLOT = 64 * KROW, VSLOT = 64 * VROW, VBASE = 3 * KSLOT;
     const int lkv = tid >> 3, lch = tid & 7;
     const bf16* kp = Kg + (size_t)lkv * ld + lch * 8;
     const bf16* vp = Vg + (size_t)lkv * ld + lch * 8;
     u32x4 kreg = *(const u32x4*)kp, vreg0 = *(const u32x4*)vp, vreg1 = (u32x4){0u, 0u, 0u, 0u};
     if (DV == 128) vreg1 = *(const u32x4*)(vp + 64);
     LAS unsigned char* kdst = lds + lkv * KROW + lch * 16;
-    LAS unsigned char* vdst = lds + VOFF + lkv * VROW + lch * 16;
+    LAS unsigned char* vdst = lds + VBASE + lkv * VROW + lch * 16;
     const LAS unsigned char* kfr = lds + r32 * KROW + hi * 16;
-    const LAS unsigned char* vfr = lds + VOFF + (4 * hi + ((lane & 15) >> 2)) * VROW + (16 * ((lane >> 4) & 1) + 4 * (lane & 3)) * 2;
+    const LAS unsigned char* vfr = lds + VBASE + (4 * hi + ((lane & 15) >> 2)) * VROW + (16 * ((lane >> 4) & 1) + 4 * (lane & 3)) * 2;
+#define ATT_LOADT(tt) do { const size_t adv_ = (size_t)(tt) * 64 * ld; kreg = *(const u32x4*)(kp + adv_); vreg0 = *(const u32x4*)(vp + adv_); if (DV == 128) vreg1 = *(const u32x4*)(vp + adv_ + 64); } while (0)
+#define ATT_STORE(slot) do { *(LAS u32x4*)(kdst + (slot) * KSLOT) = kreg; *(LAS u32x4*)(vdst + (slot) * VSLOT) = vreg0; if (DV == 128) *(LAS u32x4*)(vdst + (slot) * VSLOT + 128) = vreg1; } while (0)
+#define ATT_QK(S0, S1, slot) do { _Pragma("unroll") for (int d0 = 0; d0 < 4; ++d0) { \
+        const bf16x8 k0_ = *(const LAS bf16x8*)(kfr + (slot) * KSLOT + d0 * 32), k1_ = *(const LAS bf16x8*)(kfr + (slot) * KSLOT + 32 * KROW + d0 * 32); \
+        S0 = MFMA32(k0_, qr[d0], S0); S1 = MFMA32(k1_, qr[d0], S1); } } while (0)
+    __syncthreads();
+    ATT_STORE(0);
+    f32x16 s0, s1;
+    if (PIPE) {
+        __syncthreads();
+        ATT_LOADT(nt > 1 ? 1 : 0);
+        mod.cinit(s0, s1, 0);
+        ATT_QK(s0, s1, 0);
+    } else {
+        ATT_LOADT(nt > 1 ? 1 : 0);
+    }
+    int sc = 0, sn = 1, snn = 2;
     for (int t = 0; t < nt; ++t) {
+        if (!(VAR & 8)) ATT_STORE(sn);
         __syncthreads();
-        *(LAS u32x4*)kdst = kreg; *(LAS u32x4*)vdst = vreg0; if (DV == 128) *(LAS u32x4*)(vdst + 128) = vreg1;
-        __syncthreads();
-        if (t + 1 < nt) { const size_t adv = (size_t)(t + 1) * 64 * ld; kreg = *(const u32x4*)(kp + adv); vreg0 = *(const u32x4*)(vp + adv); if (DV == 128) vreg1 = *(const u32x4*)(vp + adv + 64); }
-        if (mod.active(t)) {
-            f32x16 p0 = {}, p1 = {};
-#pragma unroll
-            for (int d0 = 0; d0 < 4; ++d0) {
-                const bf16x8 k0 = *(const LAS bf16x8*)(kfr + d0 * 32), k1 = *(const LAS bf16x8*)(kfr + 32 * KROW + d0 * 32);
-                p0 = MFMA32(k0, qr[d0], p0); p1 = MFMA32(k1, qr[d0], p1);
+        if (!(VAR & 8)) { const int tn = t + 2 < nt ? t + 2 : nt - 1; ATT_LOADT(tn); }
+        __builtin_amdgcn_sched_barrier(0);
+        f32x16 n0, n1;
+        if (PIPE) {
+            mod.cinit(n0, n1, t + 1);
+            if (!(VAR & 4)) ATT_QK(n0, n1, sn);
+        } else {
+            mod.cinit(s0, s1, t);
+            if (!(VAR & 4)) ATT_QK(s0, s1, sc);
+        }
+        float rs = 0.f;
+#pragma unroll
+        for (int r = 0; r < 16; ++r) { if (!(VAR & 1)) { s0[r] = __builtin_amdgcn_exp2f(s0[r]); s1[r] = __builtin_amdgcn_exp2f(s1[r]); } rs += s0[r] + s1[r]; }
+        l += rs;
+        bf16x8 pa[4];
+        { u32x4 w;
+          w.x = cvtpk(s0[0], s0[1]); w.y = cvtpk(s0[2], s0[3]); w.z = cvtpk(s0[4], s0[5]); w.w = cvtpk(s0[6], s0[7]); pa[0] = __builtin_bit_cast(bf16x8, w);
+          w.x = cvtpk(s0[8], s0[9]); w.y = cvtpk(s0[10], s0[11]); w.z = cvtpk(s0[12], s0[13]); w.w = cvtpk(s0[14], s0[15]); pa[1] = __builtin_bit_cast(bf16x8, w);
+          w.x = cvtpk(s1[0], s1[1]); w.y = cvtpk(s1[2], s1[3]); w.z = cvtpk(s1[4], s1[5]); w.w = cvtpk(s1[6], s1[7]); pa[2] = __builtin_bit_cast(bf16x8, w);
+          w.x = cvtpk(s1[8], s1[9]); w.y = cvtpk(s1[10], s1[11]); w.z = cvtpk(s1[12], s1[13]); w.w = cvtpk(s1[14], s1[15]); pa[3] = __builtin_bit_cast(bf16x8, w); }
+        if (!(VAR & 2)) {
+#pragma unroll
+        for (int db = 0; db < DV / 32; ++db)
+#pragma unroll
+            for (int c = 0; c < 4; ++c) {
+                const s16x4 lo4 = vtr(vfr + sc * VSLOT + (16 * c) * VROW + db * 64), hi4 = vtr(vfr + sc * VSLOT + (16 * c + 8) * VROW + db * 64);
+                const bf16x8 vf = (bf16x8){lo4[0], lo4[1], lo4[2], lo4[3], hi4[0], hi4[1], hi4[2], hi4[3]};
+                o[db] = MFMA32(vf, pa[c], o[db]);
             }
-            mod.apply(p0, p1, t);
-            float mx = fmaxf(p0[0], p1[0]);
-#pragma unroll
-            for (int r = 1; r < 16; ++r) mx = fmaxf(mx, fmaxf(p0[r], p1[r]));
-            mx = fmaxf(mx, __shfl_xor(mx, 32));
-            const float mn = fmaxf(m, mx), al = __builtin_amdgcn_exp2f(m - mn);
-            m = mn;
-            float rs = 0.f;
-#pragma unroll
-            for (int r = 0; r < 16; ++r) { p0[r] = __builtin_amdgcn_exp2f(p0[r] - mn); p1[r] = __builtin_amdgcn_exp2f(p1[r] - mn); rs += p0[r] + p1[r]; }
-            l = l * al + rs;
-#pragma unroll
-            for (int db = 0; db < DV / 32; ++db) o[db] *= al;
-            bf16x8 pa[4];
-            { u32x4 w;
-              w.x = cvtpk(p0[0], p0[1]); w.y = cvtpk(p0[2], p0[3]); w.z = cvtpk(p0[4], p0[5]); w.w = cvtpk(p0[6], p0[7]); pa[0] = __builtin_bit_cast(bf16x8, w);
-              w.x = cvtpk(p0[8], p0[9]); w.y = cvtpk(p0[10], p0[11]); w.z = cvtpk(p0[12], p0[13]); w.w = cvtpk(p0[14], p0[15]); pa[1] = __builtin_bit_cast(bf16x8, w);
-              w.x = cvtpk(p1[0], p1[1]); w.y = cvtpk(p1[2], p1[3]); w.z = cvtpk(p1[4], p1[5]); w.w = cvtpk(p1[6], p1[7]); pa[2] = __builtin_bit_cast(bf16x8, w);
-              w.x = cvtpk(p1[8], p1[9]); w.y = cvtpk(p1[10], p1[11]); w.z = cvtpk(p1[12], p1[13]); w.w = cvtpk(p1[14], p1[15]); pa[3] = __builtin_bit_cast(bf16x8, w); }
-#pragma unroll
-            for (int db = 0; db < DV / 32; ++db)
-#pragma unroll
-                for (int c = 0; c < 4; ++c) {
-                    const s16x4 lo4 = vtr(vfr + (16 * c) * VROW + db * 64), hi4 = vtr(vfr + (16 * c + 8) * VROW + db * 64);
-                    const bf16x8 vf = (bf16x8){lo4[0], lo4[1], lo4[2], lo4[3], hi4[0], hi4[1], hi4[2], hi4[3]};
-                    o[db] = MFMA32(vf, pa[c], o[db]);
-                    if (DV == 128 && c == 3) __builtin_amdgcn_sched_barrier(0);
-                }
-        }
-    }
+        } else { o[0][0] += __builtin_bit_cast(float, (int)pa[0][0] + (int)pa[1][1] + (int)pa[2][2] + (int)pa[3][3]); }
+        if (PIPE) { s0 = n0; s1 = n1; }
+        { const int tmp = sc; sc = sn; sn = snn; snn = tmp; }
+    }
+#undef ATT_LOADT
+#undef ATT_STORE
+#undef ATT_QK
 }
 
 __device__ __forceinline__ void load_q(bf16x8 (&qr)[4], const bf16* qrow, int hi) {
@@ -487,22 +588,23 @@
     for (int g = 0; g < 4; ++g) { u32x2 w; w.x = cvtpk(v[4 * g], v[4 * g + 1]); w.y = cvtpk(v[4 * g + 2], v[4 * g + 3]); *(u32x2*)(dst + 8 * g + 4 * hi) = w; }
 }
 
-__device__ __forceinline__ void gqa_unit(LAS unsigned char* lds, const bf16* qkv, bf16* O, int b, int head, int qb, int tid, int wid, int lane) {
+template <int VAR>
+__device__ __forceinline__ void gqa_unit(LAS unsigned char* lds, const bf16* qkv, bf16* O, float negM, int b, int head, int qb, int tid, int wid, int lane) {
     asm volatile("" : "+v"(tid));
     lane = tid & 63; const int r32 = lane & 31, hi = lane >> 5;
     const size_t tok0 = (size_t)b * SEQ, qtok = tok0 + qb * 256 + wid * 32 + r32;
     bf16x8 qr[4]; load_q(qr, qkv + qtok * LD1 + head * 64, hi);
     const bf16* Kg = qkv + tok0 * LD1 + 1024 + (head >> 2) * 64;
     f32x16 o[2]; o[0] = (f32x16){}; o[1] = (f32x16){};
-    float m = -1e30f, l = 0.f;
-    ModNone mod;
-    attn_loop<64, ModNone>(lds, Kg, Kg + 256, LD1, SEQ / 64, qr, o, m, l, mod, tid, lane, r32, hi);
+    float l = 0.f;
+    ModNone mod; mod.negM = negM;
+    attn_loop<64, true, ModNone, VAR>(lds, Kg, Kg + 256, LD1, SEQ / 64, qr, o, l, mod, tid, lane, r32, hi);
     const float inv = 1.0f / (l + __shfl_xor(l, 32));
     bf16* orow = O + qtok * DM + head * 64;
     store_o32(orow, o[0] * inv, hi); store_o32(orow + 32, o[1] * inv, hi);
 }
 
-__device__ __forceinline__ void na_unit(LAS unsigned char* lds, const bf16* qkv, bf16* O, const float* rpb, int b, int h, int g, int tid, int wid, int lane) {
+__device__ __forceinline__ void na_unit(LAS unsigned char* lds, const bf16* qkv, bf16* O, const float* rpb, float negM, int b, int h, int g, int tid, int wid, int lane) {
     asm volatile("" : "+v"(tid));
     lane = tid & 63; const int r32 = lane & 31, hi = lane >> 5;
     const int r = 4 * g + (wid >> 1), c = 32 * (wid & 1) + r32;
@@ -511,20 +613,20 @@
     bf16x8 qr[4]; load_q(qr, qkv + qtok * LD0 + 1536 + h * 64, hi);
     const bf16* Kg = qkv + (tok0 + (size_t)lo * 64) * LD0 + 2048 + h * 64;
     f32x16 o[2]; o[0] = (f32x16){}; o[1] = (f32x16){};
-    float m = -1e30f, l = 0.f;
-    ModNA mod; mod.rpb_h = rpb + h * 15 * 31; mod.r = r; mod.c = c; mod.cs = clampi(c - 8, 0, 48); mod.rs = clampi(r - 4, 0, 24); mod.lo = lo; mod.hi = hi;
-    attn_loop<64, ModNA>(lds, Kg, Kg + 512, LD0, hirow - lo + 1, qr, o, m, l, mod, tid, lane, r32, hi);
+    float l = 0.f;
+    ModNA mod; mod.negM = negM; mod.rpb_h = rpb + h * 15 * 31; mod.r = r; mod.c = c; mod.cs = clampi(c - 8, 0, 48); mod.rs = clampi(r - 4, 0, 24); mod.lo = lo; mod.hi = hi;
+    attn_loop<64, true, ModNA>(lds, Kg, Kg + 512, LD0, hirow - lo + 1, qr, o, l, mod, tid, lane, r32, hi);
     const float inv = 1.0f / (l + __shfl_xor(l, 32));
     bf16* orow = O + qtok * DM + 512 + h * 64;
     store_o32(orow, o[0] * inv, hi); store_o32(orow + 32, o[1] * inv, hi);
 }
 
-__device__ __forceinline__ void diff_unit(LAS unsigned char* lds, const bf16* qkv, bf16* O, float* stash  , const float* subg, float lam, float post, int b, int h, int qb, int tid, int wid, int lane) {
+__device__ __forceinline__ void diff_unit(LAS unsigned char* lds, const bf16* qkv, bf16* O, float* stash  , const float* subg, float lam, float post, float negM, int b, int h, int qb, int tid, int wid, int lane) {
     asm volatile("" : "+v"(tid));
     lane = tid & 63; const int r32 = lane & 31, hi = lane >> 5;
     const int qpos = qb * 256 + wid * 32 + r32;
     const size_t tok0 = (size_t)b * SEQ, qtok = tok0 + qpos;
-    ModAlibi mod; mod.slope = __builtin_amdgcn_exp2f(-2.0f * (float)(h + 1)) * L2E; mod.qpos = qpos; mod.hi = hi;
+    ModAlibi mod; mod.negM = negM; mod.slope = __builtin_amdgcn_exp2f(-2.0f * (float)(h + 1)) * L2E; mod.qpos = qpos; mod.hi = hi;
     const bf16* Vg = qkv + tok0 * LD0 + 1024 + h * 128;
 #pragma unroll 1
     for (int c = 0; c < 2; ++c) {
@@ -533,8 +635,8 @@
         f32x16 o[4];
 #pragma unroll
         for (int db = 0; db < 4; ++db) o[db] = (f32x16){};
-        float m = -1e30f, l = 0.f;
-        attn_loop<128, ModAlibi>(lds, Kg, Vg, LD0, SEQ / 64, qr, o, m, l, mod, tid, lane, r32, hi);
+        float l = 0.f;
+        attn_loop<128, false, ModAlibi>(lds, Kg, Vg, LD0, SEQ / 64, qr, o, l, mod, tid, lane, r32, hi);
         const float coef = (c == 0 ? 1.0f : -lam) / (l + __shfl_xor(l, 32));
         f32x4* st = (f32x4*)(stash + (size_t)tid * 64);
         if (c == 0) {
@@ -575,84 +677,87 @@
 #define X (kargs()->out)
 #define XN ((bf16*)(WSP + WS_XN))
 #define BIG ((bf16*)(WSP + WS_BIG))
+#define SS(k) ((float*)(WSP + WS_S) + (size_t)(k) * NTOK)
 
     for (int ph = kargs()->lo; ph < kargs()->hi; ++ph) {
         int tid_ = threadIdx.x; asm volatile("" : "+v"(tid_));
         const int tid = tid_, lane = tid & 63, wave = __builtin_amdgcn_readfirstlane(tid >> 6);
         if (ph == 0) {
             convert_weights(a, lds, gw, ngw, wave, lane);
-            norm_phase(inp(a, 0), inp(a, 1), inp(a, 2), nullptr, X, XN, 1, gw, ngw, lane);
+            { float* Sz = SS(1); for (int i = bid * NTHREADS + tid; i < 7 * NTOK; i += G * NTHREADS) Sz[i] = 0.f; }
+            norm_phase(inp(a, 0), inp(a, 1), nullptr, nullptr, X, XN, 1, gw, ngw, lane, SS(0));
+        } else if (ph == 17) {
+            norm_phase(X, nullptr, inp(a, 27) + DM, nullptr, X, nullptr, 3, gw, ngw, lane);
         } else {
-            const int L = (ph - 1) / 11, s = (ph - 1) % 11;
-            if (s == 0 || s == 8) {
-                const int i = 2 * L + (s == 8);
-                pg8::Gemm g{XN, (const bf16*)(WSP + WS_FFN + (size_t)i * SZ_FFN), NTOK, 2 * DFF, DM};
+            const int L = (ph - 1) >> 3, s = (ph - 1) & 7;
+            if (s == 0 || s == 6) {
+                const int i = 2 * L + (s == 6);
+                const bf16* A = (s == 6) ? (const bf16*)(WSP + WS_XB2) : XN;
+                const float* Sa = (s == 6) ? SS(2 + 4 * L) : (L == 0 ? SS(0) : SS(3));
+                const float* Sb = (s == 0 && L == 1) ? SS(4) : nullptr;
+                pg8::Gemm g{A, (const bf16*)(WSP + WS_FFN + (size_t)i * SZ_FFN), NTOK, 2 * DFF, DM};
                 pg8::StaticOrder S; S.init(NTOK, 2 * DFF, G, bid);
-                pg8::EpiSwiglu E{BIG, DFF};
-#ifndef NO_SWIGLU
-                pg8::gemm_phase<pg8::EpiSwiglu, pg8::StaticOrder, true, true>(lds, g, S, E);
-#endif
-            } else if (s == 1 || s == 9) {
-                const int i = 2 * L + (s == 9);
+                pg8::EpiSwiglu2 E{BIG, DFF, Sa, Sb};
+                pg8::gemm_phase<pg8::EpiSwiglu2, pg8::StaticOrder, true, true>(lds, g, S, E);
+            } else if (s == 1 || s == 7) {
+                const int i = 2 * L + (s == 7);
                 pg8::Gemm g{BIG, (const bf16*)(WSP + WS_FFN + (size_t)i * SZ_FFN + SZ_GU), NTOK, DM, DFF};
                 pg8::StaticOrder S; S.init(NTOK, DM, G, bid);
-                pg8::EpiRes E{X, DM, 0.5f};
-#ifndef NO_RES
-                pg8::gemm_phase<pg8::EpiRes, pg8::StaticOrder, true, true>(lds, g, S, E);
-#endif
-            } else if (s == 6) {
+                pg8::EpiRes2 E;
+                E.xr = X; E.alpha = 0.5f * (float)kargs()->ascale; E.S2 = nullptr; E.Sin = nullptr; E.gin = nullptr; E.gout = nullptr;
+                if (s == 1) { E.xb = XN; E.S1 = SS(1 + 4 * L); if (L == 1) { E.Sin = SS(3); E.gin = inp(a, 27); } }
+                else if (L == 0) { E.xb = XN; E.S1 = SS(3); E.S2 = SS(4); E.gout = inp(a, 27); }
+                else { E.xb = nullptr; E.S1 = SS(7); }
+                pg8::gemm_phase<pg8::EpiRes2, pg8::StaticOrder, true, true>(lds, g, S, E);
+            } else if (s == 5) {
                 pg8::Gemm g{XN, (const bf16*)(WSP + (L == 0 ? WS_ABOUT : WS_COUT)), NTOK, DM, DM};
                 pg8::StaticOrder S; S.init(NTOK, DM, G, bid);
-                pg8::EpiRes E{X, DM, 1.0f};
-#ifndef NO_RES2
-                pg8::gemm_phase<pg8::EpiRes, pg8::StaticOrder, true, true>(lds, g, S, E);
-#endif
-            } else if (s == 3 && L == 0) {
+                pg8::EpiRes2 E;
+                E.xr = X; E.alpha = 1.0f * (float)kargs()->ascale; E.xb = (bf16*)(WSP + WS_XB2); E.S1 = SS(2 + 4 * L); E.S2 = nullptr; E.Sin = nullptr; E.gin = nullptr; E.gout = nullptr;
+                pg8::gemm_phase<pg8::EpiRes2, pg8::StaticOrder, true, true>(lds, g, S, E);
+            } else if (s == 2 && L == 0) {
                 pg8::Gemm g{XN, (const bf16*)(WSP + WS_ABIN), NTOK, LD0, DM};
                 pg8::StaticOrder S; S.init(NTOK, LD0, G, bid);
-                pg8::EpiBf16<0> E{BIG, LD0, nullptr, 0, 0, 1.0f};
-#ifndef NO_QKV
-                pg8::gemm_phase<pg8::EpiBf16<0>, pg8::StaticOrder, true, true>(lds, g, S, E);
-#endif
-            } else if (s == 3) {
+                pg8::EpiRow E{BIG, LD0, SS(1)};
+                pg8::gemm_phase<pg8::EpiRow, pg8::StaticOrder, true, true>(lds, g, S, E);
+            } else if (s == 2) {
                 pg8::Gemm g{XN, (const bf16*)(WSP + WS_CIN), NTOK, LD1, DM};
                 pg8::StaticOrder S; S.init(NTOK, LD1, G, bid);
-                pg8::EpiBf16<0> E{BIG, LD1, nullptr, 0, 0, 1.0f};
-#ifndef NO_QKV2
-                pg8::gemm_phase<pg8::EpiBf16<0>, pg8::StaticOrder, true, true>(lds, g, S, E);
-#endif
-            } else if (s == 2) {
-                norm_phase(X, nullptr, inp(a, 6) + L * DM, nullptr, nullptr, XN, 0, gw, ngw, lane);
-            } else if (s == 7) {
-                norm_phase(X, nullptr, inp(a, 23) + L * DM, nullptr, nullptr, XN, 0, gw, ngw, lane);
-            } else if (s == 10) {
-                if (L == 0) norm_phase(X, nullptr, inp(a, 27), inp(a, 2) + DM, X, XN, 2, gw, ngw, lane);
-                else        norm_phase(X, nullptr, inp(a, 27) + DM, nullptr, X, nullptr, 3, gw, ngw, lane);
-            } else if (s == 4) {
+                pg8::EpiRow E{BIG, LD1, SS(5)};
+                pg8::gemm_phase<pg8::EpiRow, pg8::StaticOrder, true, true>(lds, g, S, E);
+            } else if (s == 3) {
                 qknorm_phase(a, L, BIG, bid * NTHREADS + tid, G * NTHREADS, lane);
             } else {
                 if (L == 0) {
                     const float d1 = wave_sum(inp(a, 11)[lane] * inp(a, 12)[lane]), d2 = wave_sum(inp(a, 13)[lane] * inp(a, 14)[lane]);
                     const float lambda_init = 0.2f;
-                    const float lam = __expf(d1) - __expf(d2) + lambda_init;
+                    const float lam = uni(__expf(d1) - __expf(d2) + lambda_init);
+                    const float negMa = uni(-(64.0f * QSCALE * 1.01f) * wave_max(fabsf(inp(a, 9)[lane])) * wave_max(fabsf(inp(a, 10)[lane])));
+                    float rmax = 0.f;
+                    for (int i = lane; i < 8 * 15 * 31; i += 64) rmax = fmaxf(rmax, inp(a, 18)[i]);
+                    const float negMb = uni(-(64.0f * QSCALE * 1.01f) * wave_max(fabsf(inp(a, 16)[lane])) * wave_max(fabsf(inp(a, 17)[lane])) - wave_max(rmax) * L2E);
                     for (int u = bid; u < 1536 + 3072; u += G) {
                         if (u < 1536) {
 #ifndef NO_DIFF
- diff_unit(lds, BIG, XN, (float*)(WSP + WS_STASH) + (size_t)bid * 64 * NTHREADS, inp(a, 15), lam, 1.0f - lambda_init, u >> 5, (u >> 3) & 3, u & 7, tid, wave, lane);
+ diff_unit(lds, BIG, XN, (float*)(WSP + WS_STASH) + (size_t)bid * 64 * NTHREADS, inp(a, 15), lam, 1.0f - lambda_init, negMa, u >> 5, (u >> 3) & 3, u & 7, tid, wave, lane);
 #endif
  }
                         else { const int v = u - 1536;
 #ifndef NO_NA
- na_unit(lds, BIG, XN, inp(a, 18), v >> 6, (v >> 3) & 7, v & 7, tid, wave, lane);
+ na_unit(lds, BIG, XN, inp(a, 18), negMb, v >> 6, (v >> 3) & 7, v & 7, tid, wave, lane);
 #endif
  }
                     }
                 } else {
+                    const float negMc = uni(-(64.0f * QSCALE * 1.01f) * wave_max(fabsf(inp(a, 21)[lane])) * wave_max(fabsf(inp(a, 22)[lane])));
                     for (int u = bid; u < NBATCH * 16 * 8; u += G) {
 #ifndef NO_GQA
- gqa_unit(lds, BIG, XN, u >> 7, (u >> 3) & 15, u & 7, tid, wave, lane);
+ gqa_unit<0>(lds, BIG, XN, negMc, u >> 7, (u >> 3) & 15, u & 7, tid, wave, lane);
 #endif
  }
+#ifdef PROBE_VAR
+                    for (int u = bid; u < NBATCH * 16 * 8; u += G) gqa_unit<PROBE_VAR>(lds, BIG, BIG + (size_t)NTOK * LD1, negMc, u >> 7, (u >> 3) & 15, u & 7, tid, wave, lane);
+#endif
                 }
             }
         }
@@ -667,6 +772,7 @@
 #undef X
 #undef XN
 #undef BIG
+#undef SS
 #ifndef N_LAUNCH_MODE
 #define N_LAUNCH_MODE 0
 #endif
@@ -684,9 +790,14 @@
     if (grid < 0) return;
     Args a{};
     for (int i = 0; i < 28; ++i) a.in[i] = (const float*)d_in[i];
-    a.out = (float*)d_out; a.ws = (unsigned char*)d_ws; a.grid = grid;
+    a.out = (float*)d_out; a.ws = (unsigned char*)d_ws; a.grid = grid; a.ascale = 1;
 #if N_LAUNCH_MODE == 1
     for (int ph = 0; ph < NPHASES; ++ph) { a.lo = ph; a.hi = ph + 1; hipLaunchKernelGGL(trunk_fwd, dim3(grid), dim3(NTHREADS), LDS_BYTES, stream, a); }
+#elif defined(PROBE_PH)
+    const int cuts[4][2] = {{0, PROBE_PH + 1}, {PROBE_PH, PROBE_PH + 1}, {PROBE_PH + 1, NPHASES}, {0, 0}};
+    for (int li = 0; li < 3; ++li) { a.lo = cuts[li][0]; a.hi = cuts[li][1]; a.ascale = (li == 1) ? 0 : 1; void* args[] = {&a};
+        hipError_t e = hipLaunchCooperativeKernel((const void*)trunk_fwd, dim3(grid), dim3(NTHREADS), args, LDS_BYTES, stream);
+        if (e != hipSuccess) fprintf(stderr, "kernel_launch: cooperative launch failed: %s (grid %d)\n", hipGetErrorString(e), grid); }
 #else
     a.lo = 0; a.hi = NPHASES;
     void* args[] = {&a};
```
